# Optimization experiments

Measured on AMD Instinct MI355X. Metric: run time of the kernel, lower is better.

## Reference

```python
"""Hybrid parallel-head-group backbone layer for a flow-matching latent generator.

Inputs:  x (BATCH, SEQ, D_MODEL) noisy latent tokens on a GRID_W-wide raster grid,
         c (BATCH, D_MODEL) conditioning vector, ctx (BATCH, CTX_LEN, D_MODEL) context
         prefix tokens, c_ctx (D_MODEL,) learned context modulation vector, plus weights.
Output:  (BATCH, SEQ, D_MODEL) latent stream after DEPTH layers and a final RMSNorm.

Each layer: adaLN-modulated RMSNorm -> one combined input projection whose columns feed
two parallel head groups (8 Fourier channel groups: real part of the 2-D DFT over
(positions, channels); 8 bidirectional RWKV-7 heads) -> concatenation -> one output
projection -> gated residual; then adaLN-modulated RMSNorm -> gated MLP with a centred
3x3 depthwise grid convolution -> gated residual. Context tokens use the same weights,
are modulated by c_ctx and read only context tokens; latent RWKV scans start from the
final context scan states of their own direction.
"""
import jax
import jax.numpy as jnp
from jax import lax

D_MODEL = 1024
BATCH = 8
SEQ = 2048
DEPTH = 1

CTX_LEN = 256
GRID_W = 64
FOURIER_W = 512
FOURIER_GROUPS = 8
RWKV_W = D_MODEL - FOURIER_W
HEAD = 64
N_HEADS = RWKV_W // HEAD
N_DIR = 2
DECAY_RANK = 64
ICLR_RANK = 64
GATE_RANK = 128
D_FF = 2816
RWKV_PROJ_W = 3 * RWKV_W + N_DIR * DECAY_RANK + N_DIR * ICLR_RANK + GATE_RANK
PROJ_W = FOURIER_W + RWKV_PROJ_W
NORM_EPS = 1e-6
GN_EPS = 64e-5
KK_EPS = 1e-12


def rms_norm(x, g):
    xf = x.astype(jnp.float32)
    y = xf * lax.rsqrt(jnp.mean(xf * xf, axis=-1, keepdims=True) + NORM_EPS)
    return (y * g.astype(jnp.float32)).astype(x.dtype)


def modulate(h, shift, scale):
    return h * (1 + scale) + shift


def conv1d_centred(u, w):
    up = jnp.pad(u, ((0, 0), (1, 1), (0, 0)))
    return up[:, :-2] * w[0] + up[:, 1:-1] * w[1] + up[:, 2:] * w[2]


def conv2d_grid(u, w, rows):
    b, t, ch = u.shape
    g = u.reshape(b, rows, GRID_W, ch)
    y = lax.conv_general_dilated(g, w[:, :, None, :].astype(u.dtype), (1, 1), "SAME",
                                 dimension_numbers=("NHWC", "HWIO", "NHWC"),
                                 feature_group_count=ch)
    return y.reshape(b, t, ch)


def fourier_mix(u, g):
    b, t, _ = u.shape
    uf = u.astype(jnp.float32).reshape(b, t, FOURIER_GROUPS, FOURIER_W // FOURIER_GROUPS)
    y = jnp.fft.fft2(uf, axes=(1, 3), norm="ortho").real
    return rms_norm(y.reshape(b, t, FOURIER_W), g).astype(u.dtype)


def rwkv_inputs(u, conv_w, w0, w2, a0, a2, k_k, k_a):
    b, t, _ = u.shape
    rkv = conv1d_centred(u[..., :3 * RWKV_W], conv_w)
    r, k, v = jnp.split(rkv, 3, axis=-1)
    o = 3 * RWKV_W
    wd = u[..., o:o + N_DIR * DECAY_RANK].reshape(b, t, N_DIR, DECAY_RANK)
    o += N_DIR * DECAY_RANK
    ad = u[..., o:o + N_DIR * ICLR_RANK].reshape(b, t, N_DIR, ICLR_RANK)
    o += N_DIR * ICLR_RANK
    gd = u[..., o:]
    w_lora = (w0 + jnp.einsum("btdr,drc->btdc", jnp.tanh(wd), w2)).astype(jnp.float32)
    decay = jnp.exp(-jnp.exp(-jax.nn.softplus(-w_lora) - 0.5))
    a = jax.nn.sigmoid((a0 + jnp.einsum("btdr,drc->btdc", ad, a2)).astype(jnp.float32))
    kk = (k * k_k).astype(jnp.float32).reshape(b, t, N_HEADS, HEAD)
    kk = kk * lax.rsqrt(jnp.sum(kk * kk, axis=-1, keepdims=True) + KK_EPS)
    kk = kk.reshape(b, t, RWKV_W)
    kd = k.astype(jnp.float32)[:, :, None] * (1 + (a - 1) * k_a)
    return r, kd, v, kk, a, decay, gd


def _heads_time_major(x2):
    d, b, t, _ = x2.shape
    return x2.astype(jnp.float32).reshape(d, b, t, N_HEADS, HEAD).transpose(2, 0, 1, 3, 4)


def shared_dirs(x):
    return _heads_time_major(jnp.stack([x, jnp.flip(x, axis=1)], axis=0))


def per_dir(x):
    return _heads_time_major(jnp.stack([x[:, :, 0], jnp.flip(x[:, :, 1], axis=1)], axis=0))


def merge_dirs(y):
    y = y.transpose(1, 2, 0, 3, 4)
    return y[0] + jnp.flip(y[1], axis=1)


def rwkv_scan(prep, state0, readout):
    r, kd, v, kk, a, decay, _ = prep
    xs = (shared_dirs(r), per_dir(kd), shared_dirs(v), shared_dirs(kk), per_dir(a), per_dir(decay))

    def step(s, inp):
        r_t, k_t, v_t, kk_t, a_t, w_t = inp
        sa = jnp.einsum("dbhij,dbhj->dbhi", s, kk_t)
        s = (s * w_t[..., None, :] - sa[..., :, None] * (kk_t * a_t)[..., None, :]
             + v_t[..., :, None] * k_t[..., None, :])
        y = jnp.einsum("dbhij,dbhj->dbhi", s, r_t) if readout else None
        return s, y

    return lax.scan(step, state0, xs)


def rwkv_output(y, prep, g2, r_k, gn_g, gn_b):
    r, kd, v, _, _, _, gd = prep
    b, t = r.shape[:2]
    mu = jnp.mean(y, axis=-1, keepdims=True)
    var = jnp.mean(jnp.square(y - mu), axis=-1, keepdims=True)
    yn = ((y - mu) * lax.rsqrt(var + GN_EPS)).reshape(b, t, RWKV_W)
    yn = yn * gn_g.astype(jnp.float32) + gn_b.astype(jnp.float32)
    rh = r.astype(jnp.float32).reshape(b, t, N_HEADS, HEAD)
    vh = v.astype(jnp.float32).reshape(b, t, N_HEADS, HEAD)
    kdh = kd.reshape(b, t, N_DIR, N_HEADS, HEAD)
    bonus = jnp.einsum("bthn,btdhn,hn->bth", rh, kdh, r_k.astype(jnp.float32))[..., None] * vh
    gate = jax.nn.sigmoid(gd.astype(jnp.float32)) @ g2.astype(jnp.float32)
    return (yn + bonus.reshape(b, t, RWKV_W)) * gate


def token_mixer(h, hc, w_in, conv_w, w0, w2, a0, a2, g2, k_k, k_a, r_k, gn_g, gn_b,
                f_g, w_out, ctx_out):
    u = h @ w_in
    uc = hc @ (w_in if ctx_out else w_in[:, FOURIER_W:])
    uc_r = uc[..., FOURIER_W:] if ctx_out else uc
    prep_l = rwkv_inputs(u[..., FOURIER_W:], conv_w, w0, w2, a0, a2, k_k, k_a)
    prep_c = rwkv_inputs(uc_r, conv_w, w0, w2, a0, a2, k_k, k_a)
    state0 = jnp.zeros((N_DIR, hc.shape[0], N_HEADS, HEAD, HEAD), jnp.float32)
    state_c, y_c = rwkv_scan(prep_c, state0, ctx_out)
    _, y_l = rwkv_scan(prep_l, state_c, True)
    rw_l = rwkv_output(merge_dirs(y_l), prep_l, g2, r_k, gn_g, gn_b).astype(h.dtype)
    out = jnp.concatenate([fourier_mix(u[..., :FOURIER_W], f_g).astype(h.dtype), rw_l], axis=-1) @ w_out
    out_c = None
    if ctx_out:
        rw_c = rwkv_output(merge_dirs(y_c), prep_c, g2, r_k, gn_g, gn_b).astype(hc.dtype)
        out_c = jnp.concatenate([fourier_mix(uc[..., :FOURIER_W], f_g).astype(hc.dtype), rw_c], axis=-1) @ w_out
    return out, out_c


def conv_ffn(h, w_up, conv_w, conv_b, w_down, rows):
    u = h @ w_up
    if rows is None:
        u = conv1d_centred(u, conv_w[1]) + conv_b
    else:
        u = conv2d_grid(u, conv_w, rows) + conv_b
    gate, val = jnp.split(u, 2, axis=-1)
    return (jax.nn.silu(gate) * val) @ w_down


def setup_inputs(seed: int = 0) -> dict:
    key = jax.random.key(seed)
    ks = jax.random.split(key, 27)
    L, D, C, F2 = DEPTH, D_MODEL, RWKV_W, 2 * D_FF

    def nrm(i, shape, s=1.0):
        return s * jax.random.normal(ks[i], shape, jnp.float32)

    def near_one(i, shape):
        return 1.0 + nrm(i, shape, 0.05)

    centre3 = jnp.zeros((3,), jnp.float32).at[1].set(1.0)
    centre33 = jnp.zeros((3, 3), jnp.float32).at[1, 1].set(1.0)
    return {
        "x": nrm(0, (BATCH, SEQ, D)),
        "c": nrm(1, (BATCH, D)),
        "ctx": nrm(2, (BATCH, CTX_LEN, D)),
        "c_ctx": nrm(3, (D,)),
        "ada_w": nrm(4, (L, D, 6 * D), 0.5 * D ** -0.5),
        "ada_b": nrm(5, (L, 6 * D), 0.02),
        "norm1_g": near_one(6, (L, D)),
        "norm2_g": near_one(7, (L, D)),
        "w_in": nrm(8, (L, D, PROJ_W), D ** -0.5),
        "rwkv_conv_w": centre3[None, :, None] + nrm(9, (L, 3, 3 * C), 0.1),
        "decay_w0": -1.0 + nrm(10, (L, N_DIR, C), 1.5),
        "decay_w2": nrm(11, (L, N_DIR, DECAY_RANK, C), 0.1 * DECAY_RANK ** -0.5),
        "iclr_a0": nrm(12, (L, N_DIR, C), 0.5),
        "iclr_a2": nrm(13, (L, N_DIR, ICLR_RANK, C), 0.1 * ICLR_RANK ** -0.5),
        "gate_g2": nrm(14, (L, GATE_RANK, C), GATE_RANK ** -0.5),
        "k_k": 0.85 + nrm(15, (L, C), 0.05),
        "k_a": near_one(16, (L, C)),
        "r_k": nrm(17, (L, N_HEADS, HEAD), 0.1),
        "gn_g": near_one(18, (L, C)),
        "gn_b": nrm(19, (L, C), 0.02),
        "fourier_g": near_one(20, (L, FOURIER_W)),
        "w_out": nrm(21, (L, D, D), D ** -0.5),
        "ffn_w_up": nrm(22, (L, D, F2), D ** -0.5),
        "ffn_conv_w": centre33[None, :, :, None] + nrm(23, (L, 3, 3, F2), 0.1),
        "ffn_conv_b": nrm(24, (L, F2), 0.02),
        "ffn_w_down": nrm(25, (L, D_FF, D), D_FF ** -0.5),
        "final_g": near_one(26, (D,)),
    }


def reference(x, c, ctx, c_ctx, ada_w, ada_b, norm1_g, norm2_g, w_in, rwkv_conv_w,
              decay_w0, decay_w2, iclr_a0, iclr_a2, gate_g2, k_k, k_a, r_k, gn_g, gn_b,
              fourier_g, w_out, ffn_w_up, ffn_conv_w, ffn_conv_b, ffn_w_down, final_g):
    rows = x.shape[1] // GRID_W
    for l in range(DEPTH):
        last = l == DEPTH - 1
        mod_x = jax.nn.silu(c) @ ada_w[l] + ada_b[l]
        mod_c = jax.nn.silu(c_ctx) @ ada_w[l] + ada_b[l]
        sh1, sc1, g1, sh2, sc2, g2 = [m[:, None, :] for m in jnp.split(mod_x, 6, axis=-1)]
        sh1c, sc1c, g1c, sh2c, sc2c, g2c = jnp.split(mod_c, 6, axis=-1)

        h = modulate(rms_norm(x, norm1_g[l]), sh1, sc1)
        hc = modulate(rms_norm(ctx, norm1_g[l]), sh1c, sc1c)
        y, yc = token_mixer(h, hc, w_in[l], rwkv_conv_w[l], decay_w0[l], decay_w2[l],
                            iclr_a0[l], iclr_a2[l], gate_g2[l], k_k[l], k_a[l], r_k[l],
                            gn_g[l], gn_b[l], fourier_g[l], w_out[l], not last)
        x = x + g1 * y
        h = modulate(rms_norm(x, norm2_g[l]), sh2, sc2)
        x = x + g2 * conv_ffn(h, ffn_w_up[l], ffn_conv_w[l], ffn_conv_b[l], ffn_w_down[l], rows)
        if not last:
            ctx = ctx + g1c * yc
            hc = modulate(rms_norm(ctx, norm2_g[l]), sh2c, sc2c)
            ctx = ctx + g2c * conv_ffn(hc, ffn_w_up[l], ffn_conv_w[l], ffn_conv_b[l],
                                       ffn_w_down[l], None)
    return rms_norm(x, final_g)
```

## Files before the change

### kernel.hip

```cpp
#include <hip/hip_runtime.h>
#include <cstdio>
#include <cstdint>
#ifndef PROBE_DUP
#define PROBE_DUP 0
#endif
#ifndef PROBE_VAR
#define PROBE_VAR 0
#endif
#define REPS(k) for (int rep_ = 0; rep_ < ((PROBE_DUP == (k)) ? 2 : 1); ++rep_)

namespace pg8 {
#define PG8_LAS __attribute__((address_space(3)))
typedef unsigned short bf16_t;
typedef short bf16x8 __attribute__((ext_vector_type(8)));
typedef float f32x4 __attribute__((ext_vector_type(4)));
typedef unsigned u32x4 __attribute__((ext_vector_type(4)));
constexpr int BM = 256, BK = 64, HALF = 128, HTB = HALF * BK * 2, STAGE_BYTES = 8 * HTB, NXCD = 8, WGM = 8;

__host__ __device__ __forceinline__ int lds_byte(int r, int c) { const int st = (r >> 4) * 2 + (c >> 5), rr = r & 15, cc = c & 31, ob = rr * 64 + cc * 2; return st * 1024 + (ob ^ (((ob >> 9) & 1) << 5)); }
__host__ __device__ __forceinline__ void stage_rc(int b, int& R, int& C) { const int st = b / 1024, sb = b % 1024, swz = sb ^ (((sb >> 9) & 1) << 5); R = (st >> 1) * 16 + swz / 64; C = (st & 1) * 32 + (swz % 64) / 2; }
__host__ __device__ __forceinline__ int perm32(int rho) { const int n = rho >> 4, i = rho & 15; return 8 * (i >> 2) + 4 * n + (i & 3); }

struct Unit { int pm, pn, aux; };
struct Gemm { const bf16_t* A; const bf16_t* Bt; int M, N, K, lda, ldb; int ksplit; long adelta; };

struct StaticOrder {
    int nM, nN, nwg, G, c;
    __host__ __device__ void init(int M, int N, int G_, int c_) { nM = M / BM; nN = N / BM; nwg = nM * nN; G = G_; c = c_; }
    __host__ __device__ bool next(int i, Unit& u) const {
        const long L = (long)i * G + c; if (L >= nwg) return false;
        int wgid = (int)L; { const int q = nwg / NXCD, r = nwg % NXCD, xcd = wgid % NXCD, off = wgid / NXCD; wgid = (xcd < r ? xcd * (q + 1) : r * (q + 1) + (xcd - r) * q) + off; }
        const int nig = WGM * nN, gid = wgid / nig, fm = gid * WGM, gsz = (nM - fm) < WGM ? (nM - fm) : WGM;
        u.pm = fm + ((wgid % nig) % gsz); u.pn = (wgid % nig) / gsz; u.aux = 0; return true;
    }
    __device__ __forceinline__ const char* aptr(const Gemm& g, const Unit& u) const { return (const char*)g.A + (size_t)u.pm * BM * g.lda * 2; }
    __device__ __forceinline__ const char* bptr(const Gemm& g, const Unit& u) const { return (const char*)g.Bt + (size_t)u.pn * BM * g.ldb * 2; }
    __device__ __forceinline__ void a_ready(const Unit&) const {}
    __device__ __forceinline__ void done(const Unit&) const {}
};
struct DftOrder {
    int G, c;
    __device__ bool next(int i, Unit& u) const { const int L = i * G + c; if (L >= 256) return false; u.aux = L >> 7; const int r = L & 127; u.pn = r & 15; u.pm = r >> 4; return true; }
    __device__ __forceinline__ const char* aptr(const Gemm& g, const Unit& u) const { return (const char*)g.A + ((size_t)u.pm * BM * g.lda + (size_t)u.aux * 1024) * 2; }
    __device__ __forceinline__ const char* bptr(const Gemm& g, const Unit& u) const { return (const char*)g.Bt + ((size_t)u.pn * BM * g.ldb + (u.pm >= 4 ? 2048 : 0) + (size_t)u.aux * 1024) * 2; }
    __device__ __forceinline__ void a_ready(const Unit&) const {}
    __device__ __forceinline__ void done(const Unit&) const {}
};

typedef __bf16 bf2_t __attribute__((ext_vector_type(2)));
typedef float f2_t __attribute__((ext_vector_type(2)));
__device__ __forceinline__ unsigned cvt_pk_bf16(float lo, float hi) { const f2_t f = {lo, hi}; const bf2_t b = __builtin_convertvector(f, bf2_t); return __builtin_bit_cast(unsigned, b); }

struct EpiBf16 {
    static constexpr bool PERM = true, AFTER_DRAIN = false;
    bf16_t* O; int ldc; bool skip;
    __device__ __forceinline__ void operator()(const f32x4 (&acc)[2][2][4][2], const Unit& u, int wr, int wc, int fr, int fq) const {
        const int row0 = u.pm * BM + wr * 64 + fr; const int col0 = u.pn * BM + wc * 32 + 8 * fq;
        if (skip) { if (acc[0][0][0][0][0] == 12345.678f) O[0] = 1; return; }
#pragma unroll
        for (int ai = 0; ai < 2; ++ai)
#pragma unroll
            for (int m = 0; m < 4; ++m) { bf16_t* rowp = O + (size_t)(row0 + ai * HALF + m * 16) * ldc + col0;
#pragma unroll
                for (int bj = 0; bj < 2; ++bj) { const f32x4 v0 = acc[ai][bj][m][0], v1 = acc[ai][bj][m][1];
                    u32x4 w; w.x = cvt_pk_bf16(v0[0], v0[1]); w.y = cvt_pk_bf16(v0[2], v0[3]); w.z = cvt_pk_bf16(v1[0], v1[1]); w.w = cvt_pk_bf16(v1[2], v1[3]);
                    *(u32x4*)(rowp + bj * HALF) = w; } }
    }
};
struct EpiU {
    static constexpr bool PERM = true, AFTER_DRAIN = false;
    bf16_t* Uf; bf16_t* Ur;
    __device__ __forceinline__ void operator()(const f32x4 (&acc)[2][2][4][2], const Unit& u, int wr, int wc, int fr, int fq) const {
        bf16_t* base; int ldc, colt;
        if (u.pn < 2) { if (u.pm >= 64) return; base = Uf; ldc = 512; colt = u.pn * BM; } else { base = Ur; ldc = 2048; colt = (u.pn - 2) * BM; }
        const int row0 = u.pm * BM + wr * 64 + fr; const int col0 = colt + wc * 32 + 8 * fq;
#pragma unroll
        for (int ai = 0; ai < 2; ++ai)
#pragma unroll
            for (int m = 0; m < 4; ++m) { bf16_t* rowp = base + (size_t)(row0 + ai * HALF + m * 16) * ldc + col0;
#pragma unroll
                for (int bj = 0; bj < 2; ++bj) { const f32x4 v0 = acc[ai][bj][m][0], v1 = acc[ai][bj][m][1];
                    u32x4 w; w.x = cvt_pk_bf16(v0[0], v0[1]); w.y = cvt_pk_bf16(v0[2], v0[3]); w.z = cvt_pk_bf16(v1[0], v1[1]); w.w = cvt_pk_bf16(v1[2], v1[3]);
                    *(u32x4*)(rowp + bj * HALF) = w; } }
    }
};
struct EpiYpart {
    static constexpr bool PERM = true, AFTER_DRAIN = false;
    bf16_t* O;
    __device__ __forceinline__ void operator()(const f32x4 (&acc)[2][2][4][2], const Unit& u, int wr, int wc, int fr, int fq) const {
        const int row0 = u.pm * BM + wr * 64 + fr; const int col0 = u.pn * BM + wc * 32 + 8 * fq; bf16_t* base = O + (size_t)u.aux * 2048 * 4096;
#pragma unroll
        for (int ai = 0; ai < 2; ++ai)
#pragma unroll
            for (int m = 0; m < 4; ++m) { bf16_t* rowp = base + (size_t)(row0 + ai * HALF + m * 16) * 4096 + col0;
#pragma unroll
                for (int bj = 0; bj < 2; ++bj) { const f32x4 v0 = acc[ai][bj][m][0], v1 = acc[ai][bj][m][1];
                    u32x4 w; w.x = cvt_pk_bf16(v0[0], v0[1]); w.y = cvt_pk_bf16(v0[2], v0[3]); w.z = cvt_pk_bf16(v1[0], v1[1]); w.w = cvt_pk_bf16(v1[2], v1[3]);
                    *(u32x4*)(rowp + bj * HALF) = w; } }
    }
};
struct EpiF32 {
    static constexpr bool PERM = false, AFTER_DRAIN = false;
    float* C; int ldc;
    __device__ __forceinline__ void operator()(const f32x4 (&acc)[2][2][4][2], const Unit& u, int wr, int wc, int fr, int fq) const {
        const int row0 = u.pm * BM + wr * 64 + fr, col0 = u.pn * BM + wc * 32 + 4 * fq;
#pragma unroll
        for (int ai = 0; ai < 2; ++ai)
#pragma unroll
            for (int m = 0; m < 4; ++m) { float* rowp = C + (size_t)(row0 + ai * HALF + m * 16) * ldc + col0;
#pragma unroll
                for (int bj = 0; bj < 2; ++bj)
#pragma unroll
                    for (int n = 0; n < 2; ++n) *(f32x4*)(rowp + bj * HALF + n * 16) = acc[ai][bj][m][n]; }
    }
};
struct EpiResid {
    static constexpr bool PERM = false, AFTER_DRAIN = false;
    const float* base; float* out; int ldc; const float* modb; const float* adab;
    __device__ __forceinline__ void operator()(const f32x4 (&acc)[2][2][4][2], const Unit& u, int wr, int wc, int fr, int fq) const {
        const int row0 = u.pm * BM + wr * 64 + fr, col0 = u.pn * BM + wc * 32 + 4 * fq;
        const int b = (u.pm * BM) >> 11;
        f32x4 gv[2][2];
#pragma unroll
        for (int bj = 0; bj < 2; ++bj)
#pragma unroll
            for (int n = 0; n < 2; ++n) gv[bj][n] = *(const f32x4*)(modb + (size_t)b * 6144 + col0 + bj * HALF + n * 16) + *(const f32x4*)(adab + col0 + bj * HALF + n * 16);
#pragma unroll
        for (int ai = 0; ai < 2; ++ai)
#pragma unroll
            for (int m = 0; m < 4; ++m) { const size_t off = (size_t)(row0 + ai * HALF + m * 16) * ldc + col0;
#pragma unroll
                for (int bj = 0; bj < 2; ++bj)
#pragma unroll
                    for (int n = 0; n < 2; ++n) { const f32x4 bs = *(const f32x4*)(base + off + bj * HALF + n * 16);
                        *(f32x4*)(out + off + bj * HALF + n * 16) = bs + gv[bj][n] * acc[ai][bj][m][n]; } }
    }
};


struct RowSumSq {
    unsigned* xbuf;
    unsigned* cnt;
    __device__ __forceinline__ void run(const f32x4 (&v)[2][2][4][2], const Unit& u, int wr, int wc, int fr, int fq, PG8_LAS unsigned char* lds, int wid, int lane) const {
        PG8_LAS float* P = (PG8_LAS float*)lds;
        PG8_LAS float* S = (PG8_LAS float*)(lds + 4096);
#pragma unroll
        for (int ai = 0; ai < 2; ++ai)
#pragma unroll
            for (int m = 0; m < 4; ++m) {
                float s = 0.f;
#pragma unroll
                for (int bj = 0; bj < 2; ++bj)
#pragma unroll
                    for (int n = 0; n < 2; ++n) { const f32x4 x = v[ai][bj][m][n]; s += (x[0] * x[0] + x[1] * x[1]) + (x[2] * x[2] + x[3] * x[3]); }
                s += __shfl_xor(s, 16); s += __shfl_xor(s, 32);
                if (fq == 0) P[(ai * HALF + wr * 64 + m * 16 + fr) * 4 + wc] = s;
            }
        asm volatile("s_waitcnt lgkmcnt(0)" ::: "memory"); __builtin_amdgcn_s_barrier(); asm volatile("" ::: "memory");
        const int row = wid * 32 + (lane & 31);
        if (lane < 32) {
            const float t = (P[row * 4 + 0] + P[row * 4 + 1]) + (P[row * 4 + 2] + P[row * 4 + 3]);
            __hip_atomic_store(xbuf + ((size_t)(u.pm * BM + row) * 4 + u.pn), __builtin_bit_cast(unsigned, t), __ATOMIC_RELAXED, __HIP_MEMORY_SCOPE_AGENT);
        }
        asm volatile("s_waitcnt vmcnt(0)" ::: "memory");
        if (lane == 0) __hip_atomic_fetch_add(cnt + 64 * u.pm, 1u, __ATOMIC_RELAXED, __HIP_MEMORY_SCOPE_AGENT);
        if (wid == 0) {
            unsigned spins = 0;
            while ((unsigned)__builtin_amdgcn_readfirstlane(__hip_atomic_load(cnt + 64 * u.pm, __ATOMIC_RELAXED, __HIP_MEMORY_SCOPE_AGENT)) < 32u) { __builtin_amdgcn_s_sleep(2); if (++spins > (1u << 22)) break; }
            __builtin_amdgcn_fence(__ATOMIC_ACQUIRE, "agent");
        }
        asm volatile("s_waitcnt vmcnt(0) lgkmcnt(0)" ::: "memory"); __builtin_amdgcn_s_barrier(); asm volatile("" ::: "memory");
        if (lane < 32) {
            const unsigned* slot = xbuf + (size_t)(u.pm * BM + row) * 4; float t = 0.f;
#pragma unroll
            for (int q = 0; q < 4; ++q) t += __builtin_bit_cast(float, __hip_atomic_load(slot + q, __ATOMIC_RELAXED, __HIP_MEMORY_SCOPE_AGENT));
            S[row] = t;
        }
        asm volatile("s_waitcnt lgkmcnt(0)" ::: "memory"); __builtin_amdgcn_s_barrier(); asm volatile("" ::: "memory");
    }
};
struct EpiResNormMod {
    static constexpr bool PERM = false, AFTER_DRAIN = true;
    const float* base; float* out; bf16_t* H; const float* modb; const float* adab; const float* ng; int goff, shoff, scoff; RowSumSq st;
    __device__ __forceinline__ void fused(f32x4 (&acc)[2][2][4][2], const Unit& u, int wr, int wc, int fr, int fq, PG8_LAS unsigned char* lds, int wid, int lane) const {
        const int row0 = u.pm * BM + wr * 64 + fr, col0 = u.pn * BM + wc * 32 + 4 * fq; const int b = (u.pm * BM) >> 11;
        const float* mb = modb + (size_t)b * 6144;
#pragma unroll
        for (int bj = 0; bj < 2; ++bj)
#pragma unroll
            for (int n = 0; n < 2; ++n) { const int c = col0 + bj * HALF + n * 16; const f32x4 gv = *(const f32x4*)(mb + goff + c) + *(const f32x4*)(adab + goff + c);
#pragma unroll
                for (int ai = 0; ai < 2; ++ai)
#pragma unroll
                    for (int m = 0; m < 4; ++m) acc[ai][bj][m][n] *= gv; }
#pragma unroll
        for (int ai = 0; ai < 2; ++ai)
#pragma unroll
          for (int mp = 0; mp < 4; mp += 2) {
            f32x4 rv[2][2][2];
#pragma unroll
            for (int m = 0; m < 2; ++m)
#pragma unroll
                for (int bj = 0; bj < 2; ++bj)
#pragma unroll
                    for (int n = 0; n < 2; ++n) rv[m][bj][n] = *(const f32x4*)(base + (size_t)(row0 + ai * HALF + (mp + m) * 16) * 1024 + col0 + bj * HALF + n * 16);
#pragma unroll
            for (int m = 0; m < 2; ++m) { const size_t off = (size_t)(row0 + ai * HALF + (mp + m) * 16) * 1024 + col0;
#pragma unroll
                for (int bj = 0; bj < 2; ++bj)
#pragma unroll
                    for (int n = 0; n < 2; ++n) acc[ai][bj][mp + m][n] += rv[m][bj][n];
                {
                    char* xp = (char*)out + (off - col0) * 4 + (size_t)u.pn * 1024 + (wc * 4 + fq) * 32; const int mm = mp + m;
                    u32x4 w0, w1;
                    w0.x = cvt_pk_bf16(acc[ai][0][mm][0][0], acc[ai][0][mm][0][1]); w0.y = cvt_pk_bf16(acc[ai][0][mm][0][2], acc[ai][0][mm][0][3]); w0.z = cvt_pk_bf16(acc[ai][0][mm][1][0], acc[ai][0][mm][1][1]); w0.w = cvt_pk_bf16(acc[ai][0][mm][1][2], acc[ai][0][mm][1][3]);
                    w1.x = cvt_pk_bf16(acc[ai][1][mm][0][0], acc[ai][1][mm][0][1]); w1.y = cvt_pk_bf16(acc[ai][1][mm][0][2], acc[ai][1][mm][0][3]); w1.z = cvt_pk_bf16(acc[ai][1][mm][1][0], acc[ai][1][mm][1][1]); w1.w = cvt_pk_bf16(acc[ai][1][mm][1][2], acc[ai][1][mm][1][3]);
                    *(u32x4*)xp = w0; *(u32x4*)(xp + 16) = w1; }
                asm volatile("" : "+v"(acc[ai][0][mp + m][0]), "+v"(acc[ai][0][mp + m][1]), "+v"(acc[ai][1][mp + m][0]), "+v"(acc[ai][1][mp + m][1])); }
            asm volatile("" ::: "memory"); }
        st.run(acc, u, wr, wc, fr, fq, lds, wid, lane);
        const PG8_LAS float* S = (const PG8_LAS float*)(lds + 4096);
#pragma unroll
        for (int bj = 0; bj < 2; ++bj)
#pragma unroll
            for (int n = 0; n < 2; ++n) { const int c = col0 + bj * HALF + n * 16;
                const f32x4 g = *(const f32x4*)(ng + c), sc = *(const f32x4*)(mb + scoff + c) + *(const f32x4*)(adab + scoff + c) + 1.f, sh = *(const f32x4*)(mb + shoff + c) + *(const f32x4*)(adab + shoff + c);
                const f32x4 gs = g * sc;
#pragma unroll
                for (int ai = 0; ai < 2; ++ai)
#pragma unroll
                    for (int m = 0; m < 4; ++m) { const int r = ai * HALF + wr * 64 + m * 16 + fr; const float rstd = 1.f / sqrtf(S[r] * (1.f / 1024.f) + 1e-6f);
                        const f32x4 y = acc[ai][bj][m][n] * rstd * gs + sh;
                        unsigned w0 = cvt_pk_bf16(y[0], y[1]), w1 = cvt_pk_bf16(y[2], y[3]);
                        typedef unsigned u32x2 __attribute__((ext_vector_type(2)));
                        *(u32x2*)(H + (size_t)(u.pm * BM + r) * 1024 + c) = (u32x2){w0, w1}; } }
    }
};
struct EpiResNorm {
    static constexpr bool PERM = false, AFTER_DRAIN = true;
    const float* base; float* out; const float* modb; const float* adab; const float* fg; int goff; RowSumSq st;
    __device__ __forceinline__ void fused(f32x4 (&acc)[2][2][4][2], const Unit& u, int wr, int wc, int fr, int fq, PG8_LAS unsigned char* lds, int wid, int lane) const {
        const int row0 = u.pm * BM + wr * 64 + fr, col0 = u.pn * BM + wc * 32 + 4 * fq; const int b = (u.pm * BM) >> 11;
        const float* mb = modb + (size_t)b * 6144;
#pragma unroll
        for (int bj = 0; bj < 2; ++bj)
#pragma unroll
            for (int n = 0; n < 2; ++n) { const int c = col0 + bj * HALF + n * 16; const f32x4 gv = *(const f32x4*)(mb + goff + c) + *(const f32x4*)(adab + goff + c);
#pragma unroll
                for (int ai = 0; ai < 2; ++ai)
#pragma unroll
                    for (int m = 0; m < 4; ++m) acc[ai][bj][m][n] *= gv; }
#pragma unroll
        for (int ai = 0; ai < 2; ++ai)
#pragma unroll
          for (int mp = 0; mp < 4; mp += 2) {
            u32x4 rw[2][2];
#pragma unroll
            for (int m = 0; m < 2; ++m) { const char* xp = (const char*)base + (size_t)(row0 + ai * HALF + (mp + m) * 16) * 4096 + (size_t)u.pn * 1024 + (wc * 4 + fq) * 32;
                rw[m][0] = *(const u32x4*)xp; rw[m][1] = *(const u32x4*)(xp + 16); }
#pragma unroll
            for (int m = 0; m < 2; ++m) {
#pragma unroll
                for (int bj = 0; bj < 2; ++bj) { const u32x4 w = rw[m][bj];
                    acc[ai][bj][mp + m][0] += (f32x4){__builtin_bit_cast(float, w.x << 16), __builtin_bit_cast(float, w.x & 0xffff0000u), __builtin_bit_cast(float, w.y << 16), __builtin_bit_cast(float, w.y & 0xffff0000u)};
                    acc[ai][bj][mp + m][1] += (f32x4){__builtin_bit_cast(float, w.z << 16), __builtin_bit_cast(float, w.z & 0xffff0000u), __builtin_bit_cast(float, w.w << 16), __builtin_bit_cast(float, w.w & 0xffff0000u)}; }
                asm volatile("" : "+v"(acc[ai][0][mp + m][0]), "+v"(acc[ai][0][mp + m][1]), "+v"(acc[ai][1][mp + m][0]), "+v"(acc[ai][1][mp + m][1])); }
            asm volatile("" ::: "memory"); }
        st.run(acc, u, wr, wc, fr, fq, lds, wid, lane);
        const PG8_LAS float* S = (const PG8_LAS float*)(lds + 4096);
#pragma unroll
        for (int bj = 0; bj < 2; ++bj)
#pragma unroll
            for (int n = 0; n < 2; ++n) { const int c = col0 + bj * HALF + n * 16; const f32x4 g = *(const f32x4*)(fg + c);
#pragma unroll
                for (int ai = 0; ai < 2; ++ai)
#pragma unroll
                    for (int m = 0; m < 4; ++m) { const int r = ai * HALF + wr * 64 + m * 16 + fr; const float rstd = 1.f / sqrtf(S[r] * (1.f / 1024.f) + 1e-6f);
                        __builtin_nontemporal_store(acc[ai][bj][m][n] * rstd * g, (f32x4*)(out + (size_t)(u.pm * BM + r) * 1024 + c)); } }
    }
};

template <class Epi, class Sched, bool ALIGN_EPI = false, bool SP2 = false>
__device__ __forceinline__ void gemm_phase(PG8_LAS unsigned char* lds, const Gemm g, const Sched& S, const Epi& E) {
    int tid_o = threadIdx.x; asm volatile("" : "+v"(tid_o));
    const int tid = tid_o, wid = __builtin_amdgcn_readfirstlane(tid >> 6), lane = tid & 63, wr = wid >> 2, wc = wid & 3, fr = lane & 15, fq = lane >> 4;
    const int K = g.K, nt = K / BK;
    unsigned voffA[2], voffB[2];
#pragma unroll
    for (int i = 0; i < 2; ++i) { int R, C; stage_rc(tid * 16 + i * 8192, R, C); const int Rb = Epi::PERM ? ((R & ~31) + perm32(R & 31)) : R;
        voffA[i] = (unsigned)(R * g.lda + C) * 2u; voffB[i] = (unsigned)(Rb * g.ldb + C) * 2u; }
    const size_t kstep = (size_t)(BK * 2);
    const size_t hstepA = (size_t)HALF * g.lda * 2, hstepB = (size_t)HALF * g.ldb * 2;
    const unsigned ldsw = (unsigned)wid * 1024u;
    const int aoff = lds_byte(wr * 64 + fr, fq * 8), boff = lds_byte(wc * 32 + fr, fq * 8);
#define PG8_SA(b, h) (((b) * 2 + (h)) * HTB)
#define PG8_SB(b, h) ((4 + (b) * 2 + (h)) * HTB)
#define PG8_STAGE(bufoff, gbase, voff) do { _Pragma("unroll") for (int _i = 0; _i < 2; ++_i) \
        __builtin_amdgcn_global_load_lds((const unsigned*)((const char*)(gbase) + (voff)[_i]), (PG8_LAS unsigned*)(lds + (bufoff) + ldsw + _i * 8192), 16, 0, 0); } while (0)
#define PG8_LDA(dst, b, h) do { _Pragma("unroll") for (int m = 0; m < 4; ++m) _Pragma("unroll") for (int k = 0; k < 2; ++k) dst[m][k] = *(const PG8_LAS bf16x8*)(lds + PG8_SA(b, h) + aoff + m * 2048 + k * 1024); } while (0)
#define PG8_LDB(dst, b, h) do { _Pragma("unroll") for (int n = 0; n < 2; ++n) _Pragma("unroll") for (int k = 0; k < 2; ++k) dst[n][k] = *(const PG8_LAS bf16x8*)(lds + PG8_SB(b, h) + boff + n * 2048 + k * 1024); } while (0)
#define PG8_MMA(ai, bj, At, Bt) do { __builtin_amdgcn_s_setprio(1); _Pragma("unroll") for (int m = 0; m < 4; ++m) _Pragma("unroll") for (int n = 0; n < 2; ++n) _Pragma("unroll") for (int k = 0; k < 2; ++k) \
        acc[ai][bj][m][n] = __builtin_amdgcn_mfma_f32_16x16x32_bf16(Bt[n][k], At[m][k], acc[ai][bj][m][n], 0, 0, 0); __builtin_amdgcn_s_setprio(0); } while (0)
#define PG8_WAIT_V(n) asm volatile("s_waitcnt vmcnt(" #n ")" ::: "memory")
#define PG8_WAIT_L(n) asm volatile("s_waitcnt lgkmcnt(" #n ")" ::: "memory")
#define PG8_BAR __builtin_amdgcn_s_barrier()
#define PG8_SCHED __builtin_amdgcn_sched_barrier(0)
    Unit cur, nxt; int ui = 0;
    if (!S.next(0, cur)) return;
    f32x4 acc[2][2][4][2];
#pragma unroll
    for (int a = 0; a < 2; ++a)
#pragma unroll
        for (int b = 0; b < 2; ++b)
#pragma unroll
            for (int m = 0; m < 4; ++m)
#pragma unroll
                for (int n = 0; n < 2; ++n) acc[a][b][m][n] = (f32x4){0.f, 0.f, 0.f, 0.f};
    bf16x8 At[4][2], B0[2][2], B1[2][2];
    const char* cA = S.aptr(g, cur); const char* cB = S.bptr(g, cur);
    S.a_ready(cur);
    if constexpr (SP2) {
        PG8_STAGE(PG8_SB(0, 0), cB, voffB); PG8_STAGE(PG8_SB(0, 1), cB + hstepB, voffB); PG8_STAGE(PG8_SA(0, 0), cA, voffA); PG8_STAGE(PG8_SA(0, 1), cA + hstepA, voffA);
        if (wr == 1) PG8_BAR;
        PG8_WAIT_V(2); PG8_BAR;
        PG8_STAGE(PG8_SB(1, 0), cB + kstep, voffB); PG8_STAGE(PG8_SA(1, 0), cA + kstep, voffA); PG8_STAGE(PG8_SB(1, 1), cB + hstepB + kstep, voffB);
        PG8_WAIT_V(6); PG8_BAR;
    } else {
        PG8_STAGE(PG8_SB(0, 0), cB, voffB); PG8_STAGE(PG8_SA(0, 0), cA, voffA); PG8_STAGE(PG8_SB(0, 1), cB + hstepB, voffB); PG8_STAGE(PG8_SA(0, 1), cA + hstepA, voffA);
        if (wr == 1) PG8_BAR;
        PG8_WAIT_V(4); PG8_BAR;
        PG8_STAGE(PG8_SB(1, 0), cB + kstep, voffB); PG8_STAGE(PG8_SA(1, 0), cA + kstep, voffA); PG8_STAGE(PG8_SB(1, 1), cB + hstepB + kstep, voffB);
        PG8_WAIT_V(6); PG8_BAR;
    }
    for (;;) {
        const bool has_next = S.next(ui + 1, nxt);
        const char* nA = has_next ? S.aptr(g, nxt) : cA; const char* nB = has_next ? S.bptr(g, nxt) : cB;
        for (int t = 0; t < nt; t += 2) {
            const bool last = (t == nt - 2);
            const long d1 = (g.ksplit > 0 && t + 1 >= g.ksplit) ? g.adelta : 0, d2 = (g.ksplit > 0 && !last && t + 2 >= g.ksplit) ? g.adelta : 0, d3 = (g.ksplit > 0 && !last && t + 3 >= g.ksplit) ? g.adelta : 0;
            const char* a1 = cA + (size_t)(t + 1) * kstep + d1;
            const char* a2 = (last ? nA : cA + (size_t)(t + 2) * kstep) + d2; const char* b2 = last ? nB : cB + (size_t)(t + 2) * kstep;
            const char* a3 = (last ? nA : cA + (size_t)(t + 2) * kstep) + kstep + d3; const char* b3 = b2 + kstep;
            if (last && has_next) S.a_ready(nxt);
            if constexpr (SP2) {
            PG8_LDB(B0, 0, 0); PG8_LDB(B1, 0, 1); PG8_SCHED; PG8_LDA(At, 0, 0); PG8_STAGE(PG8_SA(1, 1), a1 + hstepA, voffA);
            PG8_WAIT_V(8); PG8_WAIT_L(0); PG8_BAR; PG8_MMA(0, 0, At, B0); PG8_MMA(0, 1, At, B1); PG8_BAR; PG8_SCHED;
            PG8_LDA(At, 0, 1); PG8_STAGE(PG8_SB(0, 0), b2, voffB); PG8_STAGE(PG8_SB(0, 1), b2 + hstepB, voffB); PG8_STAGE(PG8_SA(0, 0), a2, voffA);
            PG8_WAIT_V(8); PG8_WAIT_L(0); PG8_BAR; PG8_MMA(1, 0, At, B0); PG8_MMA(1, 1, At, B1); PG8_BAR; PG8_SCHED;
            PG8_LDB(B0, 1, 0); PG8_LDB(B1, 1, 1); PG8_SCHED; PG8_LDA(At, 1, 0); PG8_STAGE(PG8_SA(0, 1), a2 + hstepA, voffA);
            PG8_WAIT_V(8); PG8_WAIT_L(0); PG8_BAR; PG8_MMA(0, 0, At, B0); PG8_MMA(0, 1, At, B1); PG8_BAR; PG8_SCHED;
            PG8_LDA(At, 1, 1); PG8_STAGE(PG8_SB(1, 0), b3, voffB); PG8_STAGE(PG8_SB(1, 1), b3 + hstepB, voffB); PG8_STAGE(PG8_SA(1, 0), a3, voffA);
            PG8_WAIT_V(8); PG8_WAIT_L(0); PG8_BAR; PG8_MMA(1, 0, At, B0); PG8_MMA(1, 1, At, B1); PG8_BAR; PG8_SCHED;
            } else {
            PG8_LDB(B0, 0, 0); PG8_SCHED; PG8_LDA(At, 0, 0); PG8_STAGE(PG8_SA(1, 1), a1 + hstepA, voffA);
            PG8_WAIT_L(8); PG8_BAR; PG8_WAIT_L(0); PG8_MMA(0, 0, At, B0); PG8_BAR; PG8_SCHED;
            PG8_LDB(B1, 0, 1); PG8_STAGE(PG8_SB(0, 0), b2, voffB);
            PG8_BAR; PG8_WAIT_L(0); PG8_MMA(0, 1, At, B1); PG8_BAR;
            PG8_LDA(At, 0, 1); PG8_STAGE(PG8_SA(0, 0), a2, voffA);
            PG8_BAR; PG8_WAIT_L(0); PG8_MMA(1, 0, At, B0); PG8_BAR; PG8_SCHED;
            PG8_STAGE(PG8_SB(0, 1), b2 + hstepB, voffB);
            PG8_WAIT_V(6); PG8_BAR; PG8_MMA(1, 1, At, B1); PG8_BAR;
            PG8_LDB(B0, 1, 0); PG8_SCHED; PG8_LDA(At, 1, 0); PG8_STAGE(PG8_SA(0, 1), a2 + hstepA, voffA);
            PG8_WAIT_L(8); PG8_BAR; PG8_WAIT_L(0); PG8_MMA(0, 0, At, B0); PG8_BAR; PG8_SCHED;
            PG8_LDB(B1, 1, 1); PG8_STAGE(PG8_SB(1, 0), b3, voffB);
            PG8_BAR; PG8_WAIT_L(0); PG8_MMA(0, 1, At, B1); PG8_BAR;
            PG8_LDA(At, 1, 1); PG8_STAGE(PG8_SA(1, 0), a3, voffA);
            PG8_BAR; PG8_WAIT_L(0); PG8_MMA(1, 0, At, B0); PG8_BAR; PG8_SCHED;
            PG8_STAGE(PG8_SB(1, 1), b3 + hstepB, voffB);
            PG8_WAIT_V(6); PG8_BAR; PG8_MMA(1, 1, At, B1); PG8_BAR;
            }
        }
        if constexpr (ALIGN_EPI) { if (wr == 0) PG8_BAR; }
        if constexpr (!Epi::AFTER_DRAIN) { E(acc, cur, wr, wc, fr, fq); S.done(cur); }
        if (!has_next) break;
#pragma unroll
        for (int a = 0; a < 2; ++a)
#pragma unroll
            for (int b = 0; b < 2; ++b)
#pragma unroll
                for (int m = 0; m < 4; ++m)
#pragma unroll
                    for (int n = 0; n < 2; ++n) acc[a][b][m][n] = (f32x4){0.f, 0.f, 0.f, 0.f};
        cur = nxt; cA = nA; cB = nB; ++ui;
        if constexpr (ALIGN_EPI) { if (wr == 1) PG8_BAR; }
    }
    PG8_WAIT_V(0);
    if constexpr (!ALIGN_EPI) { if (wr == 0) PG8_BAR; }
    PG8_BAR;
    if constexpr (Epi::AFTER_DRAIN) { E.fused(acc, cur, wr, wc, fr, fq, lds, wid, lane); S.done(cur); }
#undef PG8_SA
#undef PG8_SB
#undef PG8_STAGE
#undef PG8_LDA
#undef PG8_LDB
#undef PG8_MMA
#undef PG8_WAIT_V
#undef PG8_WAIT_L
#undef PG8_BAR
#undef PG8_SCHED
}
}

constexpr int NWAVES = 8;
constexpr int D = 1024, BATCH = 8, SEQ = 2048, CTXL = 256;
constexpr int MLAT = BATCH * SEQ;
constexpr int MCTX = BATCH * CTXL;
constexpr int MTOT = MLAT + MCTX;
constexpr int FW = 512, CW = 512, NH = 8, HD = 64;
constexpr int PROJ = 2432, PROJP = 2560;
constexpr int DFF = 2816, F2 = 5632;
constexpr int MODW = 6 * D;

constexpr size_t MiB = 1u << 20;
constexpr size_t WS_CTL = 0, CTL_ZERO_BYTES = 1 * MiB;
constexpr size_t WS_PTRS = 128 * 1024;
constexpr size_t WS_ALT = 480 * 1024;
constexpr size_t WS_MOD = 256 * 1024;
constexpr size_t WS_WOUT = 1 * MiB;
constexpr size_t WS_UR = 3 * MiB;
constexpr size_t WS_H = 75 * MiB;
constexpr size_t WS_WIN = 111 * MiB;
constexpr size_t WS_ADFT = 116 * MiB;
constexpr size_t WS_UF = 124 * MiB;
constexpr size_t WS_PQT = 140 * MiB;
constexpr size_t OUT_YF = 0;
constexpr size_t REC_BYTES = 10496, REC_BATCH = (size_t)144 * 8 * 2 * REC_BYTES;
constexpr size_t WS_REC06 = 75 * MiB, OUT_REC7 = 32 * MiB;
constexpr size_t WS_VD = 237 * MiB;
constexpr size_t OUT_SGD = 56 * MiB, OUT_COEF = 60 * MiB;
static_assert(WS_REC06 + 7 * REC_BATCH <= WS_VD && OUT_REC7 + REC_BATCH <= OUT_SGD && WS_VD + 18 * MiB <= 256 * MiB, "record regions");
constexpr size_t WS_W2T = 512 * 1024, WS_A2T = WS_W2T + 131072, WS_G2T = WS_A2T + 131072;
constexpr size_t WS_Y0 = 3 * MiB, WS_Y1 = 19 * MiB;
constexpr size_t WS_FN = 52 * MiB;
constexpr size_t WS_AR = 75 * MiB;
constexpr size_t WS_WUP = 35 * MiB;
constexpr size_t WS_WDN = 46 * MiB;
constexpr size_t WS_H2 = 3 * MiB;
constexpr size_t WS_XBUF = 156 * MiB;
constexpr size_t WS_U2 = 160 * MiB;
constexpr size_t WS_ACT = 52 * MiB;
constexpr size_t WS_END = 256 * MiB;
constexpr int CW_BAR = 4096;
constexpr int CW_MODCNT = 3840;
constexpr int CW_SEAM = 16384, SEAM_BANK = 4096;

constexpr int RING_BYTES = 131072;
constexpr int LDSCTL_OFF = RING_BYTES, MISC_OFF = LDSCTL_OFF + 320;
constexpr int LDS_BYTES = 147456;

#define LAS __attribute__((address_space(3)))
typedef unsigned short bf16;
typedef unsigned v4u __attribute__((ext_vector_type(4)));
typedef unsigned v2u __attribute__((ext_vector_type(2)));
typedef float f32x4 __attribute__((ext_vector_type(4)));
#define LDS_WAIT() asm volatile("s_waitcnt lgkmcnt(0)" ::: "memory")
__device__ __forceinline__ unsigned f2bf(float f) { unsigned u = __builtin_bit_cast(unsigned, f); return (u + 0x7fffu + ((u >> 16) & 1u)) >> 16; }
__device__ __forceinline__ unsigned pk2(float lo, float hi) { return f2bf(lo) | (f2bf(hi) << 16); }
__device__ __forceinline__ float bf2f(unsigned short b) { return __builtin_bit_cast(float, ((unsigned)b) << 16); }
__device__ __forceinline__ float bflo(unsigned w) { return __builtin_bit_cast(float, w << 16); }
__device__ __forceinline__ float bfhi(unsigned w) { return __builtin_bit_cast(float, w & 0xffff0000u); }
__device__ __forceinline__ float sigmoidf_(float x) { return 1.f / (1.f + __expf(-x)); }
__device__ __forceinline__ float wave_sum(float v) {
#pragma unroll
    for (int o = 1; o < 64; o <<= 1) v += __shfl_xor(v, o);
    return v;
}

#define XB_TMO      128
#define XB_XCNT(j)  (256  + 64 * (j))
#define XB_XSUB(j)  (1280 + 64 * (j))
#define XB_XGEN(j)  (2304 + 64 * (j))
#define XB_TOP      3328
#define XB_TOPGEN   3392
#define XCD_BAR_WORDS 3456
#define XB_SPIN_CAP (1u << 20)
__device__ __forceinline__ unsigned xb_ld(unsigned* p)              { return __hip_atomic_load(p, __ATOMIC_RELAXED, __HIP_MEMORY_SCOPE_AGENT); }
__device__ __forceinline__ unsigned xb_add(unsigned* p, unsigned v) { return __hip_atomic_fetch_add(p, v, __ATOMIC_RELAXED, __HIP_MEMORY_SCOPE_AGENT); }
__device__ __forceinline__ unsigned xb_xcc_id() { return (unsigned)__builtin_amdgcn_s_getreg((3 << 11) | 20) & 0xFu; }
#define XB_SPIN(cond, bar) do { unsigned _sp = 0; while (cond) { __builtin_amdgcn_s_sleep(1); \
    if ((++_sp & 255u) == 0u) { if (xb_ld(&(bar)[XB_TMO])) break; if (_sp > XB_SPIN_CAP) { atomicAdd(&(bar)[XB_TMO], 1u); break; } } } } while (0)
struct XcdBarrier { unsigned* bar; unsigned x; volatile LAS unsigned* st; };
__device__ __forceinline__ XcdBarrier xcd_barrier_post(unsigned* bar, volatile LAS unsigned* st) {
    XcdBarrier b; b.bar = bar; b.x = xb_xcc_id(); b.st = st;
    if (threadIdx.x == 0) (void)xb_add(&bar[XB_XCNT(b.x)], 1u);
    return b;
}
__device__ __forceinline__ void xcd_barrier_complete(unsigned* bar, unsigned x, unsigned& nloc, unsigned& nx) {
    const unsigned G = gridDim.x * gridDim.y * gridDim.z;
    unsigned sum, cnt, mine, sp = 0u;
    for (;;) {
        sum = 0u; cnt = 0u; mine = 0u;
#pragma unroll
        for (unsigned j = 0; j < 16; ++j) { const unsigned c = xb_ld(&bar[XB_XCNT(j)]); sum += c; cnt += (c > 0u) ? 1u : 0u; mine = (j == x) ? c : mine; }
        if (sum == G) break;
        __builtin_amdgcn_s_sleep(1);
        if ((++sp & 255u) == 0u) { if (xb_ld(&bar[XB_TMO])) break; if (sp > XB_SPIN_CAP) { atomicAdd(&bar[XB_TMO], 1u); break; } }
    }
    nloc = mine > 0u ? mine : 1u; nx = cnt > 0u ? cnt : 1u;
}
__device__ __forceinline__ void xcd_barrier(const XcdBarrier& b) {
    asm volatile("s_waitcnt vmcnt(0)" ::: "memory");
    __syncthreads();
    if (threadIdx.x == 0) {
        unsigned* bar = b.bar;
        __builtin_amdgcn_s_waitcnt(0);
        unsigned nloc = b.st[0], nx = b.st[1];
        if (nloc == 0u) { xcd_barrier_complete(bar, b.x, nloc, nx); b.st[0] = nloc; b.st[1] = nx; }
        const unsigned old = xb_add(&bar[XB_XSUB(b.x)], 1u);
        const unsigned gen = old / nloc;
        if (old + 1u == (gen + 1u) * nloc) {
            __builtin_amdgcn_fence(__ATOMIC_RELEASE, "agent");
            asm volatile("s_waitcnt vmcnt(0)" ::: "memory");
            const unsigned og = xb_add(&bar[XB_TOP], 1u);
            const unsigned tg = og / nx;
            if (og + 1u == (tg + 1u) * nx) xb_add(&bar[XB_TOPGEN], 1u);
            else XB_SPIN(xb_ld(&bar[XB_TOPGEN]) == tg, bar);
            __builtin_amdgcn_fence(__ATOMIC_ACQUIRE, "agent");
            xb_add(&bar[XB_XGEN(b.x)], 1u);
            asm volatile("s_waitcnt vmcnt(0)" ::: "memory");
        } else {
            XB_SPIN(xb_ld(&bar[XB_XGEN(b.x)]) == gen, bar);
            __builtin_amdgcn_fence(__ATOMIC_ACQUIRE, "agent");
            asm volatile("s_waitcnt vmcnt(0)" ::: "memory");
        }
    }
    __syncthreads();
}

__device__ __forceinline__ void transpose_item(const float* W, int K, int N, bf16* WT, int row_off, LAS float* scr, int item, int lane) {
    const int nblk = N / 32, kb = item / nblk, nb = item % nblk, k0 = 64 * kb, n0 = 32 * nb;
    f32x4 v[8];
#pragma unroll
    for (int i = 0; i < 8; ++i) v[i] = *(const f32x4*)(W + (size_t)(k0 + (lane >> 3) + 8 * i) * N + n0 + 4 * (lane & 7));
#pragma unroll
    for (int i = 0; i < 8; ++i) { LAS float* d = scr + ((lane >> 3) + 8 * i) * 33 + 4 * (lane & 7); d[0] = v[i].x; d[1] = v[i].y; d[2] = v[i].z; d[3] = v[i].w; }
    LDS_WAIT(); asm volatile("" ::: "memory");
    const int c = lane & 7;
#pragma unroll
    for (int j = 0; j < 4; ++j) { const int n = (lane >> 3) + 8 * j; const LAS float* s = scr + (8 * c) * 33 + n;
        v4u o; o.x = pk2(s[0 * 33], s[1 * 33]); o.y = pk2(s[2 * 33], s[3 * 33]); o.z = pk2(s[4 * 33], s[5 * 33]); o.w = pk2(s[6 * 33], s[7 * 33]);
        *(v4u*)(WT + (size_t)(row_off + n0 + n) * K + k0 + 8 * c) = o; }
    LDS_WAIT(); asm volatile("" ::: "memory");
}

__device__ __forceinline__ void norm_mod_row(const float* xrow, const float* g, const float* modrow, const float* adab, int shoff, int scoff, bf16* orow, int lane) {
    f32x4 v[4]; float s = 0.f;
#pragma unroll
    for (int j = 0; j < 4; ++j) { v[j] = __builtin_nontemporal_load((const f32x4*)(xrow + 4 * lane + 256 * j)); s += (v[j].x * v[j].x + v[j].y * v[j].y) + (v[j].z * v[j].z + v[j].w * v[j].w); }
    const float rstd = 1.f / sqrtf(wave_sum(s) * (1.f / D) + 1e-6f);
#pragma unroll
    for (int j = 0; j < 4; ++j) { const int c = 4 * lane + 256 * j;
        const f32x4 gg = *(const f32x4*)(g + c);
        const f32x4 sc = *(const f32x4*)(modrow + scoff + c) + *(const f32x4*)(adab + scoff + c);
        const f32x4 sh = *(const f32x4*)(modrow + shoff + c) + *(const f32x4*)(adab + shoff + c);
        const f32x4 y = (v[j] * rstd * gg) * (sc + 1.f) + sh;
        v2u o; o.x = pk2(y.x, y.y); o.y = pk2(y.z, y.w);
        *(v2u*)(orow + c) = o; }
}


__device__ __forceinline__ float sigm_fast(float x) { return __builtin_amdgcn_rcpf(1.f + __builtin_amdgcn_exp2f(-1.442695041f * x)); }
__device__ __forceinline__ float tanh_fast(float x) { return 1.f - 2.f * __builtin_amdgcn_rcpf(1.f + __builtin_amdgcn_exp2f(2.885390082f * x)); }
template <int K> __device__ __forceinline__ float dpp_shr(float x) { return __builtin_bit_cast(float, __builtin_amdgcn_update_dpp(0, __builtin_bit_cast(int, x), 0x110 | K, 0xf, 0xf, true)); }
template <int C> __device__ __forceinline__ float dpp_ctl(float x) { return __builtin_bit_cast(float, __builtin_amdgcn_update_dpp(0, __builtin_bit_cast(int, x), C, 0xf, 0xf, true)); }
template <int K> __device__ __forceinline__ float dpp_shl(float x) { return __builtin_bit_cast(float, __builtin_amdgcn_update_dpp(0, __builtin_bit_cast(int, x), 0x100 | K, 0xf, 0xf, true)); }
__device__ __forceinline__ pg8::bf16x8 pack8(const float (&a)[4], const float (&b)[4]) {
    v4u w; w.x = pg8::cvt_pk_bf16(a[0], a[1]); w.y = pg8::cvt_pk_bf16(a[2], a[3]); w.z = pg8::cvt_pk_bf16(b[0], b[1]); w.w = pg8::cvt_pk_bf16(b[2], b[3]); return __builtin_bit_cast(pg8::bf16x8, w); }
__device__ __forceinline__ pg8::bf16x8 dop4(const f32x4 v) { v4u w; w.x = pg8::cvt_pk_bf16(v[0], v[1]); w.y = pg8::cvt_pk_bf16(v[2], v[3]); w.z = 0u; w.w = 0u; return __builtin_bit_cast(pg8::bf16x8, w); }
#define GRAM(Xf, Yf) __builtin_amdgcn_mfma_f32_16x16x32_bf16(Xf[1], Yf[1], __builtin_amdgcn_mfma_f32_16x16x32_bf16(Xf[0], Yf[0], z4, 0, 0, 0), 0, 0, 0)
__device__ __forceinline__ unsigned char* recbase(unsigned char* ws, unsigned char* outb, int b) {
    return b < 7 ? ws + WS_REC06 + (size_t)b * REC_BATCH : outb + OUT_REC7;
}

struct Args { const float* in[27]; float* out; unsigned char* ws; };

__global__ void __launch_bounds__(NWAVES * 64, 2) fwd_kernel(Args args) {
    extern __shared__ __attribute__((aligned(16))) unsigned char lds_raw[];
    LAS unsigned char* lds = (LAS unsigned char*)lds_raw;
    volatile LAS unsigned* MISC = (volatile LAS unsigned*)(lds + MISC_OFF);
    const int tid0 = threadIdx.x, wave = __builtin_amdgcn_readfirstlane(tid0 >> 6);
    const int G = gridDim.x, bx = blockIdx.x;
    const int gw = bx * NWAVES + wave, NGW = G * NWAVES;
    const int NGT = G * NWAVES * 64;
#define PHASE_VARS int tid = threadIdx.x; asm volatile("" : "+v"(tid)); const int lane = tid & 63; const int gt = bx * (NWAVES * 64) + tid; (void)lane; (void)gt;
    unsigned* ctl = (unsigned*)(args.ws + WS_CTL);
    unsigned char* const P_ws = args.ws; float* const P_outp = args.out;
#define P_outb ((unsigned char*)P_outp)
#define P_modb ((float*)(P_ws + WS_MOD))
#define TABP(k) ((const float*)(const __attribute__((address_space(1))) float*)(((const unsigned long long*)(P_ws + WS_PTRS))[k]))

    for (int u = tid0; u < (LDS_BYTES - LDSCTL_OFF) / 4; u += NWAVES * 64) ((LAS unsigned*)(lds + LDSCTL_OFF))[u] = 0u;
    __syncthreads();
    XcdBarrier bar = xcd_barrier_post(ctl + CW_BAR, MISC + 8);
#define GRID_BAR() xcd_barrier(bar)

#define MOD_GEMV(IT0, IT1) \
        for (int it = (IT0) + gw; it < (IT1); it += NGW) {     \
            const int cb = it >> 5, kc = it & 31, k0 = kc * 32, n0 = cb * 256 + lane * 4; \
            float sb[9]; \
            _Pragma("unroll") for (int b = 0; b < 9; ++b) { const float cv = (b < 8) ? args.in[1][b * D + k0 + (lane & 31)] : args.in[3][k0 + (lane & 31)]; sb[b] = cv / (1.f + __expf(-cv)); } \
            f32x4 acc[9]; \
            _Pragma("unroll") for (int b = 0; b < 9; ++b) acc[b] = (f32x4){0.f, 0.f, 0.f, 0.f}; \
            _Pragma("unroll") for (int kk = 0; kk < 32; ++kk) { \
                const f32x4 wv = *(const f32x4*)(args.in[4] + (size_t)(k0 + kk) * MODW + n0); \
                _Pragma("unroll") for (int b = 0; b < 9; ++b) { const float s = __builtin_bit_cast(float, __builtin_amdgcn_readlane(__builtin_bit_cast(int, sb[b]), kk)); acc[b] += wv * s; } \
            } \
            _Pragma("unroll") for (int b = 0; b < 9; ++b) { float* p = P_modb + b * MODW + n0; atomicAdd(p, acc[b].x); atomicAdd(p + 1, acc[b].y); atomicAdd(p + 2, acc[b].z); atomicAdd(p + 3, acc[b].w); } \
        }
    {
        PHASE_VARS
        unsigned* modcnt = ctl + CW_MODCNT;
        MOD_GEMV(0, 8 * 32)
        asm volatile("s_waitcnt vmcnt(0)" ::: "memory");
        __syncthreads();
        if (tid == 0 && bx * NWAVES < 256) { __builtin_amdgcn_fence(__ATOMIC_RELEASE, "agent"); asm volatile("s_waitcnt vmcnt(0)" ::: "memory"); const int mine = (bx * NWAVES < 256) ? ((256 - bx * NWAVES) < NWAVES ? (256 - bx * NWAVES) : NWAVES) : 0;
            __hip_atomic_fetch_add(modcnt, (unsigned)mine, __ATOMIC_RELAXED, __HIP_MEMORY_SCOPE_AGENT); }
        LAS float* scr = (LAS float*)(lds + wave * 16384);
        bf16* WinT = (bf16*)(P_ws + WS_WIN);
        constexpr int I_IN = (D / 64) * (PROJ / 32);
        for (int it = gw; it < I_IN; it += NGW) transpose_item(args.in[8], D, PROJ, WinT, 0, scr, it, lane);
        for (int i = gt; i < (PROJP - PROJ) * D / 8; i += NGT) *(v4u*)(WinT + (size_t)PROJ * D + (size_t)i * 8) = (v4u){0u, 0u, 0u, 0u};
        {
            bf16* W2T = (bf16*)(P_ws + WS_W2T); bf16* A2T = (bf16*)(P_ws + WS_A2T); bf16* G2T = (bf16*)(P_ws + WS_G2T);
            for (int i = gt; i < 2 * CW * 64; i += NGT) { const int d = i >> 15, c = (i >> 6) & 511, rr = i & 63;
                W2T[i] = (bf16)f2bf(args.in[11][(size_t)(d * 64 + rr) * CW + c]); A2T[i] = (bf16)f2bf(args.in[13][(size_t)(d * 64 + rr) * CW + c]); }
            for (int i = gt; i < CW * 128; i += NGT) { const int c = i >> 7, q = i & 127; G2T[i] = (bf16)f2bf(args.in[14][(size_t)q * CW + c]); }
        }
        if (bx == 0 && tid < 27) ((const float**)(P_ws + WS_PTRS))[tid] = args.in[tid];
        __syncthreads();
        LAS float* tab = (LAS float*)lds;
        for (int m = tid; m < 2048; m += NWAVES * 64) { float sn, cs; sincospif((float)m * (1.f / 1024.f), &sn, &cs); tab[2 * m] = cs; tab[2 * m + 1] = sn; }
        __syncthreads();
        bf16* Adft = (bf16*)(P_ws + WS_ADFT);
        const float sc = 0.00276213586400995f;
        for (int i = gt; i < 2048 * 256; i += NGT) {
            const int r = i >> 8, ch = i & 255, t0 = ch * 8, k = r & 1023; const bool isS = r >= 1024;
            float v[8];
#pragma unroll
            for (int j = 0; j < 8; ++j) { const int m = (k * (t0 + j)) & 2047; v[j] = (isS ? tab[2 * m + 1] : tab[2 * m]) * sc; }
            v4u o; o.x = pk2(v[0], v[1]); o.y = pk2(v[2], v[3]); o.z = pk2(v[4], v[5]); o.w = pk2(v[6], v[7]);
            *(v4u*)(Adft + (size_t)r * 2048 + (size_t)ch * 8) = o;
        }
        if (tid == 0) { unsigned spins = 0;
            while (__hip_atomic_load(modcnt, __ATOMIC_RELAXED, __HIP_MEMORY_SCOPE_AGENT) < 256u) { __builtin_amdgcn_s_sleep(2); if (++spins > (1u << 22)) break; }
            __builtin_amdgcn_fence(__ATOMIC_ACQUIRE, "agent");
            asm volatile("s_waitcnt vmcnt(0)" ::: "memory"); }
        __syncthreads();
        {
            const float* const P_x = args.in[0];
            const float* const P_ctx = args.in[2];
            const float* const P_ada_b = args.in[5];
            const float* const P_norm1_g = args.in[6];
            bf16* Hb = (bf16*)(P_ws + WS_H);
            for (int row = gw; row < MTOT; row += NGW) {
                const float* xr = row < MLAT ? P_x + (size_t)row * D : P_ctx + (size_t)(row - MLAT) * D;
                const int mb = row < MLAT ? (row >> 11) : 8;
                norm_mod_row(xr, P_norm1_g, P_modb + (size_t)mb * MODW, P_ada_b, 0, D, Hb + (size_t)row * D, lane);
            }
        }
    }
    GRID_BAR();

    REPS(10)
    {
        PHASE_VARS
        const float* const P_w_in = TABP(8);
        pg8::Gemm g{(const bf16*)(P_ws + WS_H), (const bf16*)(P_ws + WS_WIN), MTOT, PROJP, D, D, D, 0, 0}; pg8::StaticOrder S; S.init(MTOT, PROJP, G, bx);
        pg8::EpiU E{(bf16*)(P_ws + WS_UF), (bf16*)(P_ws + WS_UR)};
        pg8::gemm_phase<pg8::EpiU, pg8::StaticOrder, true, true>(lds, g, S, E);
    }
    GRID_BAR();

    REPS(1)
    {
        PHASE_VARS
        const int g = lane >> 4, n = lane & 15;
        const bf16* U = (const bf16*)(P_ws + WS_UF); bf16* PQt = (bf16*)(P_ws + WS_PQT);
        LAS float* twt = (LAS float*)(lds + 132096);
        if (tid < 64) { float sn, cs; sincospif((float)tid * (1.f / 32.f), &sn, &cs); twt[2 * tid] = cs; twt[2 * tid + 1] = sn; }
        __syncthreads();
        pg8::bf16x8 tw[8][2];
#pragma unroll
        for (int lt = 0; lt < 8; ++lt)
#pragma unroll
            for (int ks = 0; ks < 2; ++ks) { float v[8];
#pragma unroll
                for (int i = 0; i < 8; ++i) { const int l = 16 * (lt & 3) + n, c = 32 * ks + 8 * g + i; v[i] = twt[2 * ((l * c) & 63) + (lt >> 2)]; }
                v4u w; w.x = pg8::cvt_pk_bf16(v[0], v[1]); w.y = pg8::cvt_pk_bf16(v[2], v[3]); w.z = pg8::cvt_pk_bf16(v[4], v[5]); w.w = pg8::cvt_pk_bf16(v[6], v[7]); tw[lt][ks] = __builtin_bit_cast(pg8::bf16x8, w); }
        LAS unsigned short* stg = (LAS unsigned short*)(lds + wave * 16384);
        for (int it = gw; it < BATCH * 8 * 32; it += NGW) {
            const int tb = it & 31, gq = (it >> 5) & 7, b = it >> 8;
#pragma unroll
            for (int tt = 0; tt < 4; ++tt) {
                const bf16* ur = U + (size_t)(b * SEQ + tb * 64 + tt * 16 + n) * FW + gq * 64 + 8 * g;
                const pg8::bf16x8 b0 = *(const pg8::bf16x8*)ur, b1 = *(const pg8::bf16x8*)(ur + 32);
#pragma unroll
                for (int lt = 0; lt < 8; ++lt) {
                    f32x4 acc = __builtin_amdgcn_mfma_f32_16x16x32_bf16(tw[lt][0], b0, (f32x4){0.f, 0.f, 0.f, 0.f}, 0, 0, 0);
                    acc = __builtin_amdgcn_mfma_f32_16x16x32_bf16(tw[lt][1], b1, acc, 0, 0, 0);
#pragma unroll
                    for (int e = 0; e < 4; ++e) stg[(16 * lt + 4 * g + e) * 64 + tt * 16 + n] = (unsigned short)f2bf(acc[e]);
                }
                asm volatile("" ::: "memory");
            }
            LDS_WAIT(); asm volatile("" ::: "memory");
            {
                float alt = 0.f;
#pragma unroll
                for (int q = 0; q < 8; ++q) { const v4u w = *(const LAS v4u*)(stg + lane * 64 + q * 8);
                    alt += (bflo(w.x) - bfhi(w.x)) + (bflo(w.y) - bfhi(w.y)) + (bflo(w.z) - bfhi(w.z)) + (bflo(w.w) - bfhi(w.w)); }
                atomicAdd((float*)(P_ws + WS_ALT) + b * 512 + gq * 64 + lane, alt);
            }
            bf16* pbase = PQt + (size_t)(b * 512 + gq * 64) * 4096 + tb * 64;
#pragma unroll
            for (int q = 0; q < 16; ++q) { const int ch = q * 64 + lane, rw = ch >> 3, cc = ch & 7;
                const v4u w = *(const LAS v4u*)(stg + rw * 64 + cc * 8);
                *(v4u*)(pbase + (size_t)(rw & 63) * 4096 + (rw >> 6) * 2048 + cc * 8) = w; }
            LDS_WAIT(); asm volatile("" ::: "memory");
        }
    }
    GRID_BAR();

    REPS(11)
    {
        PHASE_VARS
        pg8::Gemm g{(const bf16*)(P_ws + WS_ADFT), (const bf16*)(P_ws + WS_PQT), 2048, 4096, 1024, 2048, 4096, 0, 0}; pg8::DftOrder S{G, bx};
        pg8::EpiYpart E{(bf16*)(P_outb + OUT_YF)};
        pg8::gemm_phase<pg8::EpiYpart, pg8::DftOrder, true, true>(lds, g, S, E);
    }
    GRID_BAR();

    REPS(2)
    {
        PHASE_VARS
        const bool nost = (PROBE_DUP == 2 && (PROBE_VAR == 1 || PROBE_VAR == 5) && rep_ == 1), nold = (PROBE_DUP == 2 && PROBE_VAR == 5 && rep_ == 1);
        const int h = bx & 7, nhb = G >> 3, hb = bx >> 3;
        const bf16* Ur = (const bf16*)(P_ws + WS_UR);
        constexpr int WROW = 144;
        LAS unsigned char* WL = lds;
        LAS float* CWL = (LAS float*)(lds + 36864);
        LAS float* PRL = (LAS float*)(lds + 36864 + 2304);
        constexpr int TS = 20, TT = 64 * TS;
        LAS unsigned short* tl = (LAS unsigned short*)(lds + 40960 + wave * 8192);
        {
            const float* const P_rconv_w = TABP(9);
            const float* const P_decay_w0 = TABP(10);
            const float* const P_iclr_a0 = TABP(12);
            const float* const P_k_k = TABP(15);
            const float* const P_k_a = TABP(16);
            const float* const P_r_k = TABP(17);
            const bf16* W2T = (const bf16*)(P_ws + WS_W2T); const bf16* A2T = (const bf16*)(P_ws + WS_A2T);
            for (int i = tid; i < 4 * 64 * 8; i += NWAVES * 64) {
                const int pc = i & 7, ch = (i >> 3) & 63, td = i >> 9, typ = td >> 1, d = td & 1;
                const bf16* srcp = (typ ? A2T : W2T) + ((size_t)(d * CW + h * 64 + ch)) * 64 + pc * 8;
                *(LAS v4u*)(WL + (td * 64 + ch) * WROW + pc * 16) = *(const v4u*)srcp;
            }
            for (int i = tid; i < 9 * 64; i += NWAVES * 64) { const int ch = i & 63, ta = i >> 6, tap = ta / 3, a = ta - tap * 3; CWL[i] = P_rconv_w[tap * 1536 + a * CW + h * 64 + ch]; }
            for (int i = tid; i < 7 * 64; i += NWAVES * 64) { const int ch = i & 63, p = i >> 6;
                const float v = p == 0 ? P_decay_w0[h * 64 + ch] : p == 1 ? P_decay_w0[CW + h * 64 + ch] : p == 2 ? P_iclr_a0[h * 64 + ch] : p == 3 ? P_iclr_a0[CW + h * 64 + ch]
                              : p == 4 ? P_k_k[h * 64 + ch] : p == 5 ? P_k_a[h * 64 + ch] : P_r_k[h * 64 + ch];
                PRL[i] = v; }
        }
        __syncthreads();
        for (int bi = hb * NWAVES + wave; bi < BATCH * 144; bi += nhb * NWAVES) {
            int ln = lane; asm volatile("" : "+v"(ln)); ln &= 63;
            const int g = ln >> 4, n = ln & 15, rowD0 = 4 * g;
            const int b = bi / 144, sc = bi - b * 144;
            const bool lat = sc >= 16;
            const int t0 = lat ? (sc - 16) * 16 : sc * 16, T = lat ? SEQ : CTXL, rowbase = lat ? b * SEQ : MLAT + b * CTXL;
            const int t = t0 + n, row = rowbase + t;
            const bf16* ur = nold ? Ur + (size_t)(ln & 15) * 2048 + 4096 : Ur + (size_t)row * 2048;
            const int om = (t > 0) ? -2048 : 0, op = (t < T - 1) ? 2048 : 0; const float m0 = (t > 0) ? 1.f : 0.f, m2 = (t < T - 1) ? 1.f : 0.f;
            v2u cu[3][4][3];
#pragma unroll
            for (int a = 0; a < 3; ++a)
#pragma unroll
                for (int ct = 0; ct < 4; ++ct) { const int col = a * CW + h * 64 + 16 * ct + 4 * g;
                    cu[a][ct][0] = *(const v2u*)(ur + om + col); cu[a][ct][1] = *(const v2u*)(ur + col); cu[a][ct][2] = *(const v2u*)(ur + op + col); }
            v4u wraw[2][2]; pg8::bf16x8 bad[2][2];
#pragma unroll
            for (int d = 0; d < 2; ++d)
#pragma unroll
                for (int ks = 0; ks < 2; ++ks) { wraw[d][ks] = *(const v4u*)(ur + 1536 + d * 64 + 32 * ks + 8 * g); bad[d][ks] = *(const pg8::bf16x8*)(ur + 1664 + d * 64 + 32 * ks + 8 * g); }
            f32x4 accw[2][4], acca[2][4];
#pragma unroll
            for (int d = 0; d < 2; ++d) {
#pragma unroll
                for (int ct = 0; ct < 4; ++ct) { accw[d][ct] = (f32x4){0.f, 0.f, 0.f, 0.f}; acca[d][ct] = (f32x4){0.f, 0.f, 0.f, 0.f}; }
#pragma unroll
                for (int ks = 0; ks < 2; ++ks) {
                    const v4u wr_ = wraw[d][ks]; v4u wt;
                    wt.x = pg8::cvt_pk_bf16(tanh_fast(bflo(wr_.x)), tanh_fast(bfhi(wr_.x))); wt.y = pg8::cvt_pk_bf16(tanh_fast(bflo(wr_.y)), tanh_fast(bfhi(wr_.y)));
                    wt.z = pg8::cvt_pk_bf16(tanh_fast(bflo(wr_.z)), tanh_fast(bfhi(wr_.z))); wt.w = pg8::cvt_pk_bf16(tanh_fast(bflo(wr_.w)), tanh_fast(bfhi(wr_.w)));
                    const pg8::bf16x8 bwd = __builtin_bit_cast(pg8::bf16x8, wt);
#pragma unroll
                    for (int ct = 0; ct < 4; ++ct) {
                        const LAS unsigned char* wp = WL + (d * 64 + 16 * ct + n) * WROW + (32 * ks + 8 * g) * 2;
                        accw[d][ct] = __builtin_amdgcn_mfma_f32_16x16x32_bf16(*(const LAS pg8::bf16x8*)wp, bwd, accw[d][ct], 0, 0, 0);
                        acca[d][ct] = __builtin_amdgcn_mfma_f32_16x16x32_bf16(*(const LAS pg8::bf16x8*)(wp + 128 * WROW), bad[d][ks], acca[d][ct], 0, 0, 0);
                    }
                }
            }
            float Rv[4][4], Kv[4][4], Vv[4][4];
#pragma unroll
            for (int a = 0; a < 3; ++a)
#pragma unroll
                for (int ct = 0; ct < 4; ++ct) {
                    const int cb = a * 64 + 16 * ct + 4 * g;
                    const v2u u0 = cu[a][ct][0], u1 = cu[a][ct][1], u2 = cu[a][ct][2];
                    const f32x4 c0 = *(const LAS f32x4*)(CWL + cb) * m0, c1 = *(const LAS f32x4*)(CWL + 192 + cb), c2 = *(const LAS f32x4*)(CWL + 384 + cb) * m2;
                    const float x0 = c0.x * bflo(u0.x) + c1.x * bflo(u1.x) + c2.x * bflo(u2.x);
                    const float x1 = c0.y * bfhi(u0.x) + c1.y * bfhi(u1.x) + c2.y * bfhi(u2.x);
                    const float x2 = c0.z * bflo(u0.y) + c1.z * bflo(u1.y) + c2.z * bflo(u2.y);
                    const float x3 = c0.w * bfhi(u0.y) + c1.w * bfhi(u1.y) + c2.w * bfhi(u2.y);
                    if (a == 0) { Rv[ct][0] = x0; Rv[ct][1] = x1; Rv[ct][2] = x2; Rv[ct][3] = x3; }
                    else if (a == 1) { Kv[ct][0] = x0; Kv[ct][1] = x1; Kv[ct][2] = x2; Kv[ct][3] = x3; }
                    else { Vv[ct][0] = x0; Vv[ct][1] = x1; Vv[ct][2] = x2; Vv[ct][3] = x3; }
                }
            float KKv[4][4]; float ss = 0.f;
#pragma unroll
            for (int ct = 0; ct < 4; ++ct) { const f32x4 kkp = *(const LAS f32x4*)(PRL + 4 * 64 + 16 * ct + 4 * g);
                KKv[ct][0] = Kv[ct][0] * kkp.x; KKv[ct][1] = Kv[ct][1] * kkp.y; KKv[ct][2] = Kv[ct][2] * kkp.z; KKv[ct][3] = Kv[ct][3] * kkp.w;
#pragma unroll
                for (int e = 0; e < 4; ++e) ss += KKv[ct][e] * KKv[ct][e]; }
            ss += __shfl_xor(ss, 16); ss += __shfl_xor(ss, 32);
            { const float rs = 1.f / sqrtf(ss + 1e-12f);
#pragma unroll
              for (int ct = 0; ct < 4; ++ct)
#pragma unroll
                  for (int e = 0; e < 4; ++e) KKv[ct][e] *= rs; }
#pragma unroll
            for (int ct = 0; ct < 4; ++ct)
#pragma unroll
                for (int e = 0; e < 4; e += 2) { const unsigned vp_ = pg8::cvt_pk_bf16(Vv[ct][e], Vv[ct][e + 1]); tl[2 * TT + (16 * ct + 4 * g + e) * TS + n] = (unsigned short)vp_; tl[2 * TT + (16 * ct + 4 * g + e + 1) * TS + n] = (unsigned short)(vp_ >> 16); }
            LDS_WAIT(); asm volatile("" ::: "memory");
            {
                unsigned char* vd = P_ws + WS_VD + ((size_t)bi * 8 + h) * 2048;
#pragma unroll
                for (int it = 0; it < 4; ++it) { const v2u w = *(const LAS v2u*)(tl + 2 * TT + (16 * it + n) * TS + 4 * g); if (!nost) __builtin_nontemporal_store(w, (v2u*)(vd + it * 512 + ln * 8)); }
            }
            float cpart = 0.f;
#pragma unroll 1
            for (int d = 0; d < 2; ++d) {
                unsigned char* rec = recbase(P_ws, P_outb, b) + ((size_t)(sc * 8 + h) * 2 + d) * REC_BYTES;
                f32x4 aw[4], aa[4];
#pragma unroll
                for (int ct = 0; ct < 4; ++ct) {
#pragma unroll
                    for (int e = 0; e < 4; ++e) { aw[ct][e] = d ? accw[1][ct][e] : accw[0][ct][e]; aa[ct][e] = d ? acca[1][ct][e] : acca[0][ct][e]; } }
                pg8::bf16x8 Qf[2], Pf[2], Ktf[2], Btf[2];
#pragma unroll
                for (int m = 0; m < 2; ++m) {
                    float Qv[2][4], Pv[2][4], Ktv[2][4], Btv[2][4];
#pragma unroll
                    for (int cc = 0; cc < 2; ++cc) {
                        const int ct = 2 * m + cc, cb = 16 * ct + 4 * g;
                        const f32x4 w0p = *(const LAS f32x4*)(PRL + d * 64 + cb), a0p = *(const LAS f32x4*)(PRL + (2 + d) * 64 + cb), kap = *(const LAS f32x4*)(PRL + 5 * 64 + cb), rkp = *(const LAS f32x4*)(PRL + 6 * 64 + cb);
                        float GGv[4];
#pragma unroll
                        for (int e = 0; e < 4; ++e) {
                            const float av = sigm_fast(a0p[e] + aa[ct][e]);
                            const float kd = Kv[ct][e] * (1.f + (av - 1.f) * kap[e]), bd = KKv[ct][e] * av;
                            const float lw = -0.875038532f * sigm_fast(w0p[e] + aw[ct][e]);
                            cpart += Rv[ct][e] * kd * rkp[e];
                            float pre = lw; pre += dpp_shr<1>(pre); pre += dpp_shr<2>(pre); pre += dpp_shr<4>(pre); pre += dpp_shr<8>(pre);
                            float tot = lw; tot += dpp_ctl<0xB1>(tot); tot += dpp_ctl<0x4E>(tot); tot += dpp_ctl<0x141>(tot); tot += dpp_ctl<0x140>(tot);
                            const float cs = d ? (tot - pre + lw) : pre;
                            const float E = __builtin_amdgcn_exp2f(cs), Ei = __builtin_amdgcn_exp2f(-cs), Ex = __builtin_amdgcn_exp2f(cs - lw), gg = __builtin_amdgcn_exp2f(tot);
                            Qv[cc][e] = KKv[ct][e] * Ex; Pv[cc][e] = Rv[ct][e] * E; Ktv[cc][e] = kd * Ei; Btv[cc][e] = bd * Ei; GGv[e] = gg;
                            const int ch = 16 * ct + 4 * g + e;
                            { const unsigned kb_ = pg8::cvt_pk_bf16(Ktv[cc][e] * gg, -Btv[cc][e] * gg); tl[ch * TS + n] = (unsigned short)kb_; tl[TT + ch * TS + n] = (unsigned short)(kb_ >> 16); }
                        }
                        if (n == 0) *(LAS f32x4*)((LAS unsigned char*)tl + 7680 + 64 * ct + ln) = (f32x4){GGv[0], GGv[1], GGv[2], GGv[3]};
                        asm volatile("" ::: "memory");
                    }
                    Qf[m] = pack8(Qv[0], Qv[1]); Pf[m] = pack8(Pv[0], Pv[1]); Ktf[m] = pack8(Ktv[0], Ktv[1]); Btf[m] = pack8(Btv[0], Btv[1]);
                }
                if (!nost) { __builtin_nontemporal_store(Qf[0], (pg8::bf16x8*)(rec + ln * 16)); __builtin_nontemporal_store(Qf[1], (pg8::bf16x8*)(rec + 1024 + ln * 16));
                __builtin_nontemporal_store(Pf[0], (pg8::bf16x8*)(rec + 2048 + ln * 16)); __builtin_nontemporal_store(Pf[1], (pg8::bf16x8*)(rec + 3072 + ln * 16)); }
                const f32x4 z4 = (f32x4){0.f, 0.f, 0.f, 0.f};
                f32x4 AkT = GRAM(Ktf, Qf), Mm = GRAM(Qf, Btf), Mt = GRAM(Btf, Qf), BkT = GRAM(Ktf, Pf), BbT = GRAM(Btf, Pf);
                f32x4 R1;
#pragma unroll
                for (int e = 0; e < 4; ++e) {
                    const int rw = rowD0 + e;
                    const bool rb4c = d ? (rw > n) : (rw < n), cb4r = d ? (n > rw) : (n < rw), eq = (rw == n);
                    AkT[e] = rb4c ? AkT[e] : 0.f; Mm[e] = cb4r ? Mm[e] : 0.f; Mt[e] = rb4c ? Mt[e] : 0.f;
                    BkT[e] = (rb4c || eq) ? BkT[e] : 0.f; BbT[e] = (rb4c || eq) ? BbT[e] : 0.f;
                    R1[e] = (eq ? 1.f : 0.f) - Mt[e];
                }
                const pg8::bf16x8 oM = dop4(Mm), oMt = dop4(Mt);
                const f32x4 M2 = __builtin_amdgcn_mfma_f32_16x16x32_bf16(oMt, oM, z4, 0, 0, 0), Mt2 = __builtin_amdgcn_mfma_f32_16x16x32_bf16(oM, oMt, z4, 0, 0, 0);
                const pg8::bf16x8 oM2 = dop4(M2), oMt2 = dop4(Mt2);
                const f32x4 M4 = __builtin_amdgcn_mfma_f32_16x16x32_bf16(oMt2, oM2, z4, 0, 0, 0), Mt4 = __builtin_amdgcn_mfma_f32_16x16x32_bf16(oM2, oMt2, z4, 0, 0, 0);
                const pg8::bf16x8 oM4 = dop4(M4), oMt4 = dop4(Mt4);
                const f32x4 M8 = __builtin_amdgcn_mfma_f32_16x16x32_bf16(oMt4, oM4, z4, 0, 0, 0);
                const f32x4 R2 = __builtin_amdgcn_mfma_f32_16x16x32_bf16(oM2, dop4(R1), R1, 0, 0, 0);
                const f32x4 R3 = __builtin_amdgcn_mfma_f32_16x16x32_bf16(oM4, dop4(R2), R2, 0, 0, 0);
                const f32x4 Tt = __builtin_amdgcn_mfma_f32_16x16x32_bf16(dop4(M8), dop4(R3), R3, 0, 0, 0);
                { v4u ma; ma.x = pg8::cvt_pk_bf16(AkT[0], AkT[1]); ma.y = pg8::cvt_pk_bf16(AkT[2], AkT[3]); ma.z = pg8::cvt_pk_bf16(Tt[0], Tt[1]); ma.w = pg8::cvt_pk_bf16(Tt[2], Tt[3]);
                  if (!nost) __builtin_nontemporal_store(ma, (v4u*)(rec + 8192 + ln * 16));
                  v4u mb; mb.x = pg8::cvt_pk_bf16(BkT[0], BkT[1]); mb.y = pg8::cvt_pk_bf16(BkT[2], BkT[3]); mb.z = pg8::cvt_pk_bf16(-BbT[0], -BbT[1]); mb.w = pg8::cvt_pk_bf16(-BbT[2], -BbT[3]);
                  if (!nost) __builtin_nontemporal_store(mb, (v4u*)(rec + 9216 + ln * 16)); }
                LDS_WAIT(); asm volatile("" ::: "memory");
#pragma unroll
                for (int jt = 0; jt < 4; ++jt) { const v2u k2 = *(const LAS v2u*)(tl + (16 * jt + n) * TS + 4 * g), b2 = *(const LAS v2u*)(tl + TT + (16 * jt + n) * TS + 4 * g);
                    if (!nost) __builtin_nontemporal_store((v4u){k2.x, k2.y, b2.x, b2.y}, (v4u*)(rec + 4096 + jt * 1024 + ln * 16)); }
                if (ln < 16 && !nost) *(f32x4*)(rec + 10240 + ln * 16) = *(const LAS f32x4*)((const LAS unsigned char*)tl + 7680 + ln * 16);
                LDS_WAIT(); asm volatile("" ::: "memory");
            }
            if (lat) {
                int ln2 = lane; asm volatile("" : "+v"(ln2)); ln2 &= 63;
                const int g2_ = ln2 >> 4, row2 = rowbase + t0 + (ln2 & 15);
                const bf16* ur2 = Ur + (size_t)row2 * 2048;
                cpart += __shfl_xor(cpart, 16); cpart += __shfl_xor(cpart, 32);
                if (g2_ == 0 && !nost) ((float*)(P_outb + OUT_COEF))[(size_t)row2 * 8 + h] = cpart;
                if (!nost) {
                    const v2u sgw = *(const v2u*)(ur2 + 1792 + 16 * h + 4 * g2_);
                    bf16* sg = (bf16*)(P_outb + OUT_SGD) + (size_t)row2 * 128 + 16 * h + 4 * g2_;
                    *(v2u*)sg = (v2u){pg8::cvt_pk_bf16(sigm_fast(bflo(sgw.x)), sigm_fast(bfhi(sgw.x))), pg8::cvt_pk_bf16(sigm_fast(bflo(sgw.y)), sigm_fast(bfhi(sgw.y)))};
                }
            }
        }
    }
    GRID_BAR();

    REPS(3)
    {
        PHASE_VARS
        const bool pvA = (PROBE_DUP == 3 && PROBE_VAR == 2 && rep_ == 1), pvB = (PROBE_DUP == 3 && (PROBE_VAR == 3 || PROBE_VAR == 4) && rep_ == 1), pvC = (PROBE_DUP == 3 && PROBE_VAR == 4 && rep_ == 1);
        if (bx < 2 * BATCH * NH) {
            constexpr int SLOT = 12544, DEPTH = 8;
            const int d = bx >> 6, b = (bx >> 3) & 7, h = bx & 7;
            const unsigned char* rbase = recbase(P_ws, P_outb, b) + ((size_t)h * 2 + d) * REC_BYTES;
            const unsigned char* vbase = P_ws + WS_VD + (((size_t)b * 144) * 8 + h) * 2048;
#define RB_SC(step_) (d == 0 ? (step_) : ((step_) < 16 ? 15 - (step_) : 159 - (step_)))
#define RB_BAR() do { asm volatile("" ::: "memory"); __builtin_amdgcn_s_barrier(); asm volatile("" ::: "memory"); } while (0)
            if (wave >= 4) {
                const int w = wave - 4;
#define RB_ISSUE(step_) do { const int sc_ = RB_SC(step_); LAS unsigned char* sl_ = lds + ((step_) & (DEPTH - 1)) * SLOT; \
                    const unsigned char* rec_ = rbase + (size_t)sc_ * (16 * REC_BYTES); const unsigned char* vd_ = vbase + (size_t)sc_ * (8 * 2048); \
                    _Pragma("unroll") for (int q_ = 0; q_ < 3; ++q_) { const int id_ = w + 4 * q_; \
                        const unsigned char* src_ = (id_ < 10) ? rec_ + id_ * 1024 : vd_ + (id_ - 10) * 1024; \
                        LAS unsigned char* dst_ = sl_ + ((id_ < 10) ? id_ * 1024 : 10496 + (id_ - 10) * 1024); \
                        __builtin_amdgcn_global_load_lds((const unsigned*)(src_ + lane * 16), (LAS unsigned*)dst_, 16, 0, 0); } \
                    if (w == 0) __builtin_amdgcn_global_load_lds((const unsigned*)(rec_ + 10240 + lane * 4), (LAS unsigned*)(sl_ + 10240), 4, 0, 0); } while (0)
#define RB_WAIT6() do { if (w == 0) asm volatile("s_waitcnt vmcnt(20)" ::: "memory"); else asm volatile("s_waitcnt vmcnt(15)" ::: "memory"); } while (0)
                if (!pvB) { for (int s = 0; s < DEPTH - 1; ++s) RB_ISSUE(s);
                RB_WAIT6(); }
                RB_BAR();
                for (int s = 0; s < 144; ++s) {
                    if (!pvB) { if (s + DEPTH - 1 < 144) { RB_ISSUE(s + DEPTH - 1); RB_WAIT6(); }
                    else asm volatile("s_waitcnt vmcnt(0)" ::: "memory"); }
                    if (!pvC) RB_BAR();
                }
#undef RB_ISSUE
#undef RB_WAIT6
            } else {
                const int it = wave, g = lane >> 4, c = lane & 15;
                bf16* Yb = (bf16*)(P_ws + (d ? WS_Y1 : WS_Y0));
                f32x4 ST[4];
#pragma unroll
                for (int jt = 0; jt < 4; ++jt) ST[jt] = (f32x4){0.f, 0.f, 0.f, 0.f};
                const f32x4 z4 = (f32x4){0.f, 0.f, 0.f, 0.f};
#define BX8(v) __builtin_bit_cast(pg8::bf16x8, v)
                RB_BAR();
                v4u nQ0, nQ1, nP0, nP1, nK0, nK1, nK2, nK3, nMA, nMB; f32x4 nG0, nG1, nG2, nG3; v2u nV;
#define RB_LDS(step_) do { const LAS unsigned char* sl_ = lds + ((step_) & (DEPTH - 1)) * SLOT; \
                    nQ0 = *(const LAS v4u*)(sl_ + lane * 16); nQ1 = *(const LAS v4u*)(sl_ + 1024 + lane * 16); nP0 = *(const LAS v4u*)(sl_ + 2048 + lane * 16); nP1 = *(const LAS v4u*)(sl_ + 3072 + lane * 16); \
                    nK0 = *(const LAS v4u*)(sl_ + 4096 + lane * 16); nK1 = *(const LAS v4u*)(sl_ + 5120 + lane * 16); nK2 = *(const LAS v4u*)(sl_ + 6144 + lane * 16); nK3 = *(const LAS v4u*)(sl_ + 7168 + lane * 16); \
                    nMA = *(const LAS v4u*)(sl_ + 8192 + lane * 16); nMB = *(const LAS v4u*)(sl_ + 9216 + lane * 16); \
                    nG0 = *(const LAS f32x4*)(sl_ + 10240 + 16 * g); nG1 = *(const LAS f32x4*)(sl_ + 10240 + 64 + 16 * g); nG2 = *(const LAS f32x4*)(sl_ + 10240 + 128 + 16 * g); nG3 = *(const LAS f32x4*)(sl_ + 10240 + 192 + 16 * g); \
                    nV = *(const LAS v2u*)(sl_ + 10496 + it * 512 + lane * 8); } while (0)
                RB_LDS(0);
                for (int step = 0; step < 144; ++step) {
                    const int sc = RB_SC(step);
                    if (pvA) { RB_BAR(); continue; }
                    const v4u Q0 = nQ0, Q1 = nQ1, P0 = nP0, P1 = nP1, K0 = nK0, K1 = nK1, K2 = nK2, K3 = nK3, MA = nMA, MB = nMB; const f32x4 G0 = nG0, G1 = nG1, G2 = nG2, G3 = nG3; const v2u Vd = nV;
                    if (step + 1 < 144) RB_LDS(step + 1);
                    const v4u bs0 = (v4u){pg8::cvt_pk_bf16(ST[0][0], ST[0][1]), pg8::cvt_pk_bf16(ST[0][2], ST[0][3]), pg8::cvt_pk_bf16(ST[1][0], ST[1][1]), pg8::cvt_pk_bf16(ST[1][2], ST[1][3])};
                    const v4u bs1 = (v4u){pg8::cvt_pk_bf16(ST[2][0], ST[2][1]), pg8::cvt_pk_bf16(ST[2][2], ST[2][3]), pg8::cvt_pk_bf16(ST[3][0], ST[3][1]), pg8::cvt_pk_bf16(ST[3][2], ST[3][3])};
                    f32x4 X = __builtin_amdgcn_mfma_f32_16x16x32_bf16(BX8(Q0), BX8(bs0), z4, 0, 0, 0);
                    X = __builtin_amdgcn_mfma_f32_16x16x32_bf16(BX8(Q1), BX8(bs1), X, 0, 0, 0);
                    X = __builtin_amdgcn_mfma_f32_16x16x32_bf16(BX8(((v4u){MA.x, MA.y, 0u, 0u})), BX8(((v4u){Vd.x, Vd.y, 0u, 0u})), X, 0, 0, 0);
                    const f32x4 U = __builtin_amdgcn_mfma_f32_16x16x32_bf16(BX8(((v4u){MA.z, MA.w, 0u, 0u})), BX8(((v4u){pg8::cvt_pk_bf16(X[0], X[1]), pg8::cvt_pk_bf16(X[2], X[3]), 0u, 0u})), z4, 0, 0, 0);
                    const v4u vu = (v4u){Vd.x, Vd.y, pg8::cvt_pk_bf16(U[0], U[1]), pg8::cvt_pk_bf16(U[2], U[3])};
                    if (sc >= 16) {
                        f32x4 Y = __builtin_amdgcn_mfma_f32_16x16x32_bf16(BX8(P0), BX8(bs0), z4, 0, 0, 0);
                        Y = __builtin_amdgcn_mfma_f32_16x16x32_bf16(BX8(P1), BX8(bs1), Y, 0, 0, 0);
                        Y = __builtin_amdgcn_mfma_f32_16x16x32_bf16(BX8(MB), BX8(vu), Y, 0, 0, 0);
                        bf16* yp = Yb + (size_t)(b * SEQ + (sc - 16) * 16 + 4 * g) * CW + h * 64 + 16 * it + c;
                        if (!pvB) { const unsigned y01 = pg8::cvt_pk_bf16(Y[0], Y[1]), y23 = pg8::cvt_pk_bf16(Y[2], Y[3]); yp[0] = (bf16)y01; yp[CW] = (bf16)(y01 >> 16); yp[2 * CW] = (bf16)y23; yp[3 * CW] = (bf16)(y23 >> 16); } else asm volatile("" :: "v"(Y[0]), "v"(Y[1]), "v"(Y[2]), "v"(Y[3]));
                    }
                    ST[0] = __builtin_amdgcn_mfma_f32_16x16x32_bf16(BX8(K0), BX8(vu), G0 * ST[0], 0, 0, 0);
                    ST[1] = __builtin_amdgcn_mfma_f32_16x16x32_bf16(BX8(K1), BX8(vu), G1 * ST[1], 0, 0, 0);
                    ST[2] = __builtin_amdgcn_mfma_f32_16x16x32_bf16(BX8(K2), BX8(vu), G2 * ST[2], 0, 0, 0);
                    ST[3] = __builtin_amdgcn_mfma_f32_16x16x32_bf16(BX8(K3), BX8(vu), G3 * ST[3], 0, 0, 0);
                    if (!pvC) RB_BAR();
                }
#undef RB_LDS
            }
#undef RB_SC
#undef RB_BAR
        } else {
        {
            const int xw = (bx - 2 * BATCH * NH) * NWAVES + wave, XNW = (G - 2 * BATCH * NH) * NWAVES;
            for (int it = 8 * 32 + xw; it < 24 * 32; it += XNW) {
                const int cb = it >> 5, kc = it & 31, k0 = kc * 32, n0 = cb * 256 + lane * 4;
                float sb[9];
#pragma unroll
                for (int b = 0; b < 9; ++b) { const float cv = (b < 8) ? args.in[1][b * D + k0 + (lane & 31)] : args.in[3][k0 + (lane & 31)]; sb[b] = cv / (1.f + __expf(-cv)); }
                f32x4 acc[9];
#pragma unroll
                for (int b = 0; b < 9; ++b) acc[b] = (f32x4){0.f, 0.f, 0.f, 0.f};
#pragma unroll
                for (int kk = 0; kk < 32; ++kk) {
                    const f32x4 wv = *(const f32x4*)(args.in[4] + (size_t)(k0 + kk) * MODW + n0);
#pragma unroll
                    for (int b = 0; b < 9; ++b) { const float s = __builtin_bit_cast(float, __builtin_amdgcn_readlane(__builtin_bit_cast(int, sb[b]), kk)); acc[b] += wv * s; }
                }
#pragma unroll
                for (int b = 0; b < 9; ++b) { float* p = P_modb + b * MODW + n0; atomicAdd(p, acc[b].x); atomicAdd(p + 1, acc[b].y); atomicAdd(p + 2, acc[b].z); atomicAdd(p + 3, acc[b].w); }
            }
            LAS float* scr0 = (LAS float*)(lds + wave * 16384);
            bf16* WoutT = (bf16*)(P_ws + WS_WOUT);
            for (int it = xw; it < (D / 64) * (D / 32); it += XNW) transpose_item(args.in[21], D, D, WoutT, 0, scr0, it, lane);
        }
        {
            const float* const P_w_up = TABP(22);
            const float* const P_w_down = TABP(25);
            LAS float* scr = (LAS float*)(lds + wave * 16384);
            bf16* WupT = (bf16*)(P_ws + WS_WUP); bf16* WdnT = (bf16*)(P_ws + WS_WDN);
            constexpr int I_UP = (D / 64) * (F2 / 32), I_DN = (DFF / 64) * (D / 32);
            (void)P_w_down; (void)WdnT; (void)I_DN;
            for (int it = (bx - 2 * BATCH * NH) * NWAVES + wave; it < I_UP; it += (G - 2 * BATCH * NH) * NWAVES) transpose_item(P_w_up, D, F2, WupT, 0, scr, it, lane);
        }
        {
        const float* const P_fourier_g = TABP(20);
        bf16* FN = (bf16*)(P_ws + WS_FN);
        const bf16* Yf = (const bf16*)(P_outb + OUT_YF); const float* ALT = (const float*)(P_ws + WS_ALT);
        for (int row = (bx - 2 * BATCH * NH) * NWAVES + wave; row < MLAT; row += (G - 2 * BATCH * NH) * NWAVES) {
            const int b = row >> 11, k = row & (SEQ - 1), kk = k <= 1024 ? k : 2048 - k;
            float v0, v1, v2, v3, v4, v5, v6, v7;
            if (k == 1024) { const float* ap = ALT + b * 512 + lane * 8; const float s_ = 0.00276213586400995f;
                v0 = ap[0] * s_; v1 = ap[1] * s_; v2 = ap[2] * s_; v3 = ap[3] * s_; v4 = ap[4] * s_; v5 = ap[5] * s_; v6 = ap[6] * s_; v7 = ap[7] * s_; }
            else {
                const bf16* yc = Yf + (size_t)kk * 4096 + b * 512 + lane * 8; const size_t PS = (size_t)2048 * 4096, SS = (size_t)1024 * 4096;
                const v4u c0 = *(const v4u*)yc, c1 = *(const v4u*)(yc + PS), s0 = *(const v4u*)(yc + SS), s1 = *(const v4u*)(yc + SS + PS);
                const float sg = (k == 0) ? 0.f : (k < 1024 ? -1.f : 1.f);
                v0 = (bflo(c0.x) + bflo(c1.x)) + sg * (bflo(s0.x) + bflo(s1.x)); v1 = (bfhi(c0.x) + bfhi(c1.x)) + sg * (bfhi(s0.x) + bfhi(s1.x));
                v2 = (bflo(c0.y) + bflo(c1.y)) + sg * (bflo(s0.y) + bflo(s1.y)); v3 = (bfhi(c0.y) + bfhi(c1.y)) + sg * (bfhi(s0.y) + bfhi(s1.y));
                v4 = (bflo(c0.z) + bflo(c1.z)) + sg * (bflo(s0.z) + bflo(s1.z)); v5 = (bfhi(c0.z) + bfhi(c1.z)) + sg * (bfhi(s0.z) + bfhi(s1.z));
                v6 = (bflo(c0.w) + bflo(c1.w)) + sg * (bflo(s0.w) + bflo(s1.w)); v7 = (bfhi(c0.w) + bfhi(c1.w)) + sg * (bfhi(s0.w) + bfhi(s1.w));
            }
            const float ss = wave_sum((v0 * v0 + v1 * v1) + (v2 * v2 + v3 * v3) + (v4 * v4 + v5 * v5) + (v6 * v6 + v7 * v7));
            const float rstd = 1.f / sqrtf(ss * (1.f / 512.f) + 1e-6f);
            const f32x4 g0 = *(const f32x4*)(P_fourier_g + lane * 8), g1 = *(const f32x4*)(P_fourier_g + lane * 8 + 4);
            v4u o; o.x = pk2(v0 * rstd * g0.x, v1 * rstd * g0.y); o.y = pk2(v2 * rstd * g0.z, v3 * rstd * g0.w);
            o.z = pk2(v4 * rstd * g1.x, v5 * rstd * g1.y); o.w = pk2(v6 * rstd * g1.z, v7 * rstd * g1.w);
            *(v4u*)(FN + (size_t)row * FW + lane * 8) = o;
        }
        }
        }
    }
    GRID_BAR();

    REPS(4)
    {
        PHASE_VARS
        const float* const P_gn_g = TABP(18);
        const float* const P_gn_b = TABP(19);
        const float* const P_fourier_g = TABP(20);
        const int g = lane >> 4, n = lane & 15, h = wave;
        const bf16* G2T = (const bf16*)(P_ws + WS_G2T); const bf16* SG = (const bf16*)(P_outb + OUT_SGD);
        const bf16* Y0 = (const bf16*)(P_ws + WS_Y0); const bf16* Y1 = (const bf16*)(P_ws + WS_Y1);
        const float* CF = (const float*)(P_outb + OUT_COEF);
        bf16* AR = (bf16*)(P_ws + WS_AR);
        pg8::bf16x8 gw_[4][4];
#pragma unroll
        for (int ks = 0; ks < 4; ++ks)
#pragma unroll
            for (int ct = 0; ct < 4; ++ct) gw_[ks][ct] = *(const pg8::bf16x8*)(G2T + (size_t)(h * 64 + 16 * ct + n) * 128 + 32 * ks + 8 * g);
        for (int ci0 = bx; ci0 < BATCH * 128; ci0 += 2 * G) {
            pg8::bf16x8 sg_[2][4]; v2u ya_[2][4], yb_[2][4]; float cf_[2]; unsigned vv_[2][16]; int rowS[2]; bool val_[2];
#pragma unroll
            for (int s_ = 0; s_ < 2; ++s_) {
                const int cix = ci0 + s_ * G; val_[s_] = cix < BATCH * 128; const int ci = val_[s_] ? cix : ci0;
                const int b = ci >> 7, lc = ci & 127, sc = lc + 16, row = b * SEQ + lc * 16 + n; rowS[s_] = row;
#pragma unroll
                for (int ks = 0; ks < 4; ++ks) sg_[s_][ks] = *(const pg8::bf16x8*)(SG + (size_t)row * 128 + 32 * ks + 8 * g);
#pragma unroll
                for (int ct = 0; ct < 4; ++ct) { const size_t o = (size_t)row * CW + h * 64 + 16 * ct + 4 * g; ya_[s_][ct] = *(const v2u*)(Y0 + o); yb_[s_][ct] = *(const v2u*)(Y1 + o); }
                cf_[s_] = CF[(size_t)row * 8 + h];
                const unsigned short* vd = (const unsigned short*)(P_ws + WS_VD + (((size_t)(b * 144 + sc)) * 8 + h) * 2048);
#pragma unroll
                for (int ct = 0; ct < 4; ++ct)
#pragma unroll
                    for (int e = 0; e < 4; ++e) vv_[s_][ct * 4 + e] = vd[ct * 256 + (16 * (n >> 2) + 4 * g + e) * 4 + (n & 3)];
            }
#pragma unroll
            for (int s_ = 0; s_ < 2; ++s_) {
                const int row = rowS[s_];
                f32x4 gt[4];
#pragma unroll
                for (int ct = 0; ct < 4; ++ct) gt[ct] = (f32x4){0.f, 0.f, 0.f, 0.f};
#pragma unroll
                for (int ks = 0; ks < 4; ++ks)
#pragma unroll
                    for (int ct = 0; ct < 4; ++ct) gt[ct] = __builtin_amdgcn_mfma_f32_16x16x32_bf16(gw_[ks][ct], sg_[s_][ks], gt[ct], 0, 0, 0);
                f32x4 y[4]; float s = 0.f;
#pragma unroll
                for (int ct = 0; ct < 4; ++ct) { const v2u a_ = ya_[s_][ct], b_ = yb_[s_][ct]; y[ct] = (f32x4){bflo(a_.x) + bflo(b_.x), bfhi(a_.x) + bfhi(b_.x), bflo(a_.y) + bflo(b_.y), bfhi(a_.y) + bfhi(b_.y)}; s += (y[ct].x + y[ct].y) + (y[ct].z + y[ct].w); }
                s += __shfl_xor(s, 16); s += __shfl_xor(s, 32);
                const float mu = s * (1.f / 64.f); float q = 0.f;
#pragma unroll
                for (int ct = 0; ct < 4; ++ct) { y[ct] = y[ct] - mu; q += (y[ct].x * y[ct].x + y[ct].y * y[ct].y) + (y[ct].z * y[ct].z + y[ct].w * y[ct].w); }
                q += __shfl_xor(q, 16); q += __shfl_xor(q, 32);
                const float rstd = 1.f / sqrtf(q * (1.f / 64.f) + 64e-5f), cf = cf_[s_];
#pragma unroll
                for (int ct = 0; ct < 4; ++ct) {
                    const int cb = h * 64 + 16 * ct + 4 * g; const f32x4 gg = *(const f32x4*)(P_gn_g + cb), gb = *(const f32x4*)(P_gn_b + cb);
                    float o[4];
#pragma unroll
                    for (int e = 0; e < 4; ++e) { const float vv = bf2f((unsigned short)vv_[s_][ct * 4 + e]);
                        o[e] = (y[ct][e] * rstd * gg[e] + gb[e] + cf * vv) * gt[ct][e]; }
                    if (val_[s_]) *(v2u*)(AR + (size_t)row * CW + cb) = (v2u){pk2(o[0], o[1]), pk2(o[2], o[3])};
                }
            }
        }
    }
    GRID_BAR();

    REPS(12)
    {
        PHASE_VARS
        const float* const P_x = TABP(0);
        const float* const P_ada_b = TABP(5);
        const float* const P_w_out = TABP(21);
        pg8::Gemm g{(const bf16*)(P_ws + WS_FN), (const bf16*)(P_ws + WS_WOUT), MLAT, D, D, FW, D, 8, (long)WS_AR - (long)WS_FN - 8 * 128};
        pg8::StaticOrder S; S.init(MLAT, D, G, bx);
        const float* const P_norm2_g = TABP(7);
        pg8::RowSumSq st{(unsigned*)(P_ws + WS_XBUF), ctl + CW_SEAM};
        pg8::EpiResNormMod E{P_x, P_outp, (bf16*)(P_ws + WS_H2), P_modb, P_ada_b, P_norm2_g, 2 * D, 3 * D, 4 * D, st};
        pg8::gemm_phase<pg8::EpiResNormMod, pg8::StaticOrder, false, true>(lds, g, S, E);
    }
    GRID_BAR();

    for (int half = 0; half < 2; ++half) {
        const float* const P_w_up = TABP(22);
        const float* const P_fconv_w = TABP(23);
        const float* const P_fconv_b = TABP(24);
        REPS(13)
        {
            PHASE_VARS
            pg8::Gemm g{(const bf16*)(P_ws + WS_H2) + (size_t)half * 8192 * D, (const bf16*)(P_ws + WS_WUP), 8192, F2, D, D, D, 0, 0}; pg8::StaticOrder S; S.init(8192, F2, G, bx);
            pg8::EpiBf16 E{(bf16*)(P_ws + WS_U2), F2, PROBE_DUP == 13 && PROBE_VAR == 1 && rep_ == 1};
            pg8::gemm_phase<pg8::EpiBf16, pg8::StaticOrder, true, true>(lds, g, S, E);
            if (half == 0 && rep_ == 0) {
                const float* const P_w_down = TABP(25);
                const int nwg_ = (8192 / pg8::BM) * (F2 / pg8::BM), most_ = (nwg_ + G - 1) / G, n_full = nwg_ - (most_ - 1) * G, n_idle = G - n_full;
                const int first_ = n_idle > 0 ? n_full : 0, cnt_ = n_idle > 0 ? n_idle : G;
                if (bx >= first_) {
                    LAS float* scr = (LAS float*)(lds + wave * 16384); bf16* WdnT = (bf16*)(P_ws + WS_WDN);
                    for (int it = (bx - first_) * NWAVES + wave; it < (DFF / 64) * (D / 32); it += cnt_ * NWAVES) transpose_item(P_w_down, DFF, D, WdnT, 0, scr, it, lane);
                }
            }
        }
        GRID_BAR();
        REPS(5)
        {
            PHASE_VARS
            const float* const P_fconv_w = TABP(23);
            const float* const P_fconv_b = TABP(24);
            const bf16* U2 = (const bf16*)(P_ws + WS_U2); bf16* ACT = (bf16*)(P_ws + WS_ACT) + (size_t)half * 8192 * DFF;
            const int xcd = bx & 7, widx = (bx >> 3) * NWAVES + wave, nwx = (G >> 3) * NWAVES;
            for (int j = widx; j < 704; j += nwx) {
                int ln = lane; asm volatile("" : "+v"(ln));
                const int jj = 704 * xcd + j, comb = jj >> 7, r1 = jj & 127, seg = r1 & 7, gp = r1 >> 3, bl = comb / 11, fg = comb - bl * 11;
                const int f = fg * 256 + ln * 4, gc0 = seg * 8, gr = gp * 2;
                f32x4 wg[9], wv[9];
#pragma unroll
                for (int k = 0; k < 9; ++k) { wg[k] = *(const f32x4*)(P_fconv_w + (size_t)k * F2 + f); wv[k] = *(const f32x4*)(P_fconv_w + (size_t)k * F2 + DFF + f); }
                const f32x4 bg = *(const f32x4*)(P_fconv_b + f), bv = *(const f32x4*)(P_fconv_b + DFF + f);
                const int ra = gr > 0 ? gr - 1 : gr, rd = gr + 2 < 32 ? gr + 2 : gr + 1; const unsigned mra = gr > 0 ? 0xffffffffu : 0u, mrd = gr + 2 < 32 ? 0xffffffffu : 0u;
                const bf16* ub = U2 + (size_t)(bl * SEQ) * F2 + f;
                v2u cg[3][4], cv[3][4];
#define P7_LOADCOL(slot, gc) do { const int gcc = (gc) < 0 ? 0 : ((gc) > 63 ? 63 : (gc)); const unsigned mc = ((gc) < 0 || (gc) > 63) ? 0u : 0xffffffffu; \
                    const bf16* pa = ub + (size_t)(ra * 64 + gcc) * F2; const bf16* pb = ub + (size_t)(gr * 64 + gcc) * F2; const bf16* pc = pb + (size_t)64 * F2; const bf16* pd = ub + (size_t)(rd * 64 + gcc) * F2; \
                    v2u a0 = *(const v2u*)pa, a1 = *(const v2u*)pb, a2 = *(const v2u*)pc, a3 = *(const v2u*)pd, d0 = *(const v2u*)(pa + DFF), d1 = *(const v2u*)(pb + DFF), d2 = *(const v2u*)(pc + DFF), d3 = *(const v2u*)(pd + DFF); \
                    const unsigned ma_ = mc & mra, md_ = mc & mrd; \
                    cg[slot][0] = (v2u){a0.x & ma_, a0.y & ma_}; cg[slot][1] = (v2u){a1.x & mc, a1.y & mc}; cg[slot][2] = (v2u){a2.x & mc, a2.y & mc}; cg[slot][3] = (v2u){a3.x & md_, a3.y & md_}; \
                    cv[slot][0] = (v2u){d0.x & ma_, d0.y & ma_}; cv[slot][1] = (v2u){d1.x & mc, d1.y & mc}; cv[slot][2] = (v2u){d2.x & mc, d2.y & mc}; cv[slot][3] = (v2u){d3.x & md_, d3.y & md_}; } while (0)
                P7_LOADCOL(0, gc0 - 1); P7_LOADCOL(1, gc0);
#pragma unroll
                for (int j = 0; j < 8; ++j) {
                    P7_LOADCOL((j + 2) % 3, gc0 + j + 1);
#pragma unroll
                    for (int orow = 0; orow < 2; ++orow) {
                        f32x4 ga = bg, va = bv;
#pragma unroll
                        for (int dc = 0; dc < 3; ++dc) { const int sl = (j + dc) % 3;
#pragma unroll
                            for (int dr = 0; dr < 3; ++dr) { const v2u xg = cg[sl][orow + dr], xv = cv[sl][orow + dr]; const int k = dr * 3 + dc;
                                ga += wg[k] * (f32x4){bflo(xg.x), bfhi(xg.x), bflo(xg.y), bfhi(xg.y)};
                                va += wv[k] * (f32x4){bflo(xv.x), bfhi(xv.x), bflo(xv.y), bfhi(xv.y)}; } }
                        float r[4];
#pragma unroll
                        for (int q = 0; q < 4; ++q) r[q] = ga[q] * sigm_fast(ga[q]) * va[q];
                        *(v2u*)(ACT + (size_t)(bl * SEQ + (gr + orow) * 64 + gc0 + j) * DFF + f) = (v2u){pg8::cvt_pk_bf16(r[0], r[1]), pg8::cvt_pk_bf16(r[2], r[3])};
                    }
                }
#undef P7_LOADCOL
            }
        }
        GRID_BAR();
    }

    {
        PHASE_VARS
        const float* const P_ada_b = TABP(5);
        const float* const P_w_down = TABP(25);
        pg8::Gemm g{(const bf16*)(P_ws + WS_ACT), (const bf16*)(P_ws + WS_WDN), MLAT, D, DFF, DFF, DFF, 0, 0}; pg8::StaticOrder S; S.init(MLAT, D, G, bx);
        const float* const P_final_g = TABP(26);
        pg8::RowSumSq st{(unsigned*)(P_ws + WS_XBUF + 262144), ctl + CW_SEAM + SEAM_BANK};
        pg8::EpiResNorm E{P_outp, P_outp, P_modb, P_ada_b, P_final_g, 5 * D, st};
        pg8::gemm_phase<pg8::EpiResNorm, pg8::StaticOrder, false, true>(lds, g, S, E);
    }

}

extern "C" void kernel_launch(void* const* d_in, const int* in_sizes, int n_in, void* d_out, int out_size, void* d_ws, size_t ws_size, hipStream_t stream) {
    static int grid = 0;
    if (grid == 0) {
        if (n_in != 27 || out_size != MLAT * D || ws_size < WS_END) { fprintf(stderr, "kernel_launch: unexpected sizes n_in %d out %d ws %zu\n", n_in, out_size, ws_size); grid = -1; return; }
        int dev = 0, cus = 0, per_cu = 0;
        if (hipGetDevice(&dev) != hipSuccess || hipDeviceGetAttribute(&cus, hipDeviceAttributeMultiprocessorCount, dev) != hipSuccess) { grid = -1; return; }
        if (hipFuncSetAttribute((const void*)fwd_kernel, hipFuncAttributeMaxDynamicSharedMemorySize, LDS_BYTES) != hipSuccess) { fprintf(stderr, "kernel_launch: hipFuncSetAttribute failed\n"); grid = -1; return; }
        if (hipOccupancyMaxActiveBlocksPerMultiprocessor(&per_cu, (const void*)fwd_kernel, NWAVES * 64, LDS_BYTES) != hipSuccess || per_cu < 1) { fprintf(stderr, "kernel_launch: occupancy query says %d\n", per_cu); }
        (void)hipGetLastError();
        grid = cus;
    }
    if (grid < 0) return;
    if (hipMemsetAsync((char*)d_ws + WS_CTL, 0, CTL_ZERO_BYTES, stream) != hipSuccess) { fprintf(stderr, "kernel_launch: memset failed\n"); return; }
    Args a{};
    for (int i = 0; i < 27; ++i) a.in[i] = (const float*)d_in[i];
    a.out = (float*)d_out; a.ws = (unsigned char*)d_ws;
    void* kargs[] = {&a};
    hipError_t e = hipLaunchCooperativeKernel((const void*)fwd_kernel, dim3(grid), dim3(NWAVES * 64), kargs, LDS_BYTES, stream);
    if (e != hipSuccess) fprintf(stderr, "kernel_launch: cooperative launch failed: %s (grid %d)\n", hipGetErrorString(e), grid);
}
```

Before: 831.0 us.

## Replace grid barriers with counter gates and overlap prologue, scan and epilogue loads

Several unrelated changes land together. Two grid-wide barriers, after the DFT GEMM and after the first FFN conv half, become per-block done counters with spin-waits in later consumers. The modulation GEMV moves to a dedicated group of blocks, and the DFT twiddle table is now computed with hardware sin/cos. The norm prologue loads rows before waiting on the modulation counter, the RWKV scan splits leftover work across directions, and the readout loop is software-pipelined. Nontemporal loads and an adaptive spin-sleep are also added. The aim is to cut barrier stalls and expose memory-level parallelism, at the cost of subtle ordering risks from relaxed-atomic gates without acquire fences.

Result: faster. 795.1 us (-4.3%).

```diff
diff --git a/kernel.hip b/kernel.hip
--- a/kernel.hip
+++ b/kernel.hip
@@ -53,9 +53,10 @@
 
 struct EpiBf16 {
     static constexpr bool PERM = true, AFTER_DRAIN = false;
-    bf16_t* O; int ldc; bool skip;
+    bf16_t* O; int ldc; bool skip; const unsigned* gate; unsigned need;
     __device__ __forceinline__ void operator()(const f32x4 (&acc)[2][2][4][2], const Unit& u, int wr, int wc, int fr, int fq) const {
         const int row0 = u.pm * BM + wr * 64 + fr; const int col0 = u.pn * BM + wc * 32 + 8 * fq;
+        if (need) { unsigned spins_ = 0; while (__hip_atomic_load(gate, __ATOMIC_RELAXED, __HIP_MEMORY_SCOPE_AGENT) < need) { __builtin_amdgcn_s_sleep(4); if (++spins_ > (1u << 22)) break; } }
         if (skip) { if (acc[0][0][0][0][0] == 12345.678f) O[0] = 1; return; }
 #pragma unroll
         for (int ai = 0; ai < 2; ++ai)
@@ -412,7 +413,7 @@
 constexpr int MODW = 6 * D;
 
 constexpr size_t MiB = 1u << 20;
-constexpr size_t WS_CTL = 0, CTL_ZERO_BYTES = 1 * MiB;
+constexpr size_t WS_CTL = 0, CTL_ZERO_BYTES = 512 * 1024;
 constexpr size_t WS_PTRS = 128 * 1024;
 constexpr size_t WS_ALT = 480 * 1024;
 constexpr size_t WS_MOD = 256 * 1024;
@@ -427,7 +428,7 @@
 constexpr size_t REC_BYTES = 10496, REC_BATCH = (size_t)144 * 8 * 2 * REC_BYTES;
 constexpr size_t WS_REC06 = 75 * MiB, OUT_REC7 = 32 * MiB;
 constexpr size_t WS_VD = 237 * MiB;
-constexpr size_t OUT_SGD = 56 * MiB, OUT_COEF = 60 * MiB;
+constexpr size_t OUT_SGD = 56 * MiB, OUT_COEF = 60 * MiB, OUT_COEF2 = 61 * MiB;
 static_assert(WS_REC06 + 7 * REC_BATCH <= WS_VD && OUT_REC7 + REC_BATCH <= OUT_SGD && WS_VD + 18 * MiB <= 256 * MiB, "record regions");
 constexpr size_t WS_W2T = 512 * 1024, WS_A2T = WS_W2T + 131072, WS_G2T = WS_A2T + 131072;
 constexpr size_t WS_Y0 = 3 * MiB, WS_Y1 = 19 * MiB;
@@ -442,6 +443,7 @@
 constexpr size_t WS_END = 256 * MiB;
 constexpr int CW_BAR = 4096;
 constexpr int CW_MODCNT = 3840;
+constexpr int CW_F2DONE = 8192, CW_P7DONE = 8256;
 constexpr int CW_SEAM = 16384, SEAM_BANK = 4096;
 
 constexpr int RING_BYTES = 131072;
@@ -477,7 +479,7 @@
 __device__ __forceinline__ unsigned xb_ld(unsigned* p)              { return __hip_atomic_load(p, __ATOMIC_RELAXED, __HIP_MEMORY_SCOPE_AGENT); }
 __device__ __forceinline__ unsigned xb_add(unsigned* p, unsigned v) { return __hip_atomic_fetch_add(p, v, __ATOMIC_RELAXED, __HIP_MEMORY_SCOPE_AGENT); }
 __device__ __forceinline__ unsigned xb_xcc_id() { return (unsigned)__builtin_amdgcn_s_getreg((3 << 11) | 20) & 0xFu; }
-#define XB_SPIN(cond, bar) do { unsigned _sp = 0; while (cond) { __builtin_amdgcn_s_sleep(1); \
+#define XB_SPIN(cond, bar) do { unsigned _sp = 0; while (cond) { if (_sp < 32u) __builtin_amdgcn_s_sleep(1); else if (_sp < 128u) __builtin_amdgcn_s_sleep(4); else __builtin_amdgcn_s_sleep(16);     \
     if ((++_sp & 255u) == 0u) { if (xb_ld(&(bar)[XB_TMO])) break; if (_sp > XB_SPIN_CAP) { atomicAdd(&(bar)[XB_TMO], 1u); break; } } } } while (0)
 struct XcdBarrier { unsigned* bar; unsigned x; volatile LAS unsigned* st; };
 __device__ __forceinline__ XcdBarrier xcd_barrier_post(unsigned* bar, volatile LAS unsigned* st) {
@@ -531,7 +533,7 @@
     const int nblk = N / 32, kb = item / nblk, nb = item % nblk, k0 = 64 * kb, n0 = 32 * nb;
     f32x4 v[8];
 #pragma unroll
-    for (int i = 0; i < 8; ++i) v[i] = *(const f32x4*)(W + (size_t)(k0 + (lane >> 3) + 8 * i) * N + n0 + 4 * (lane & 7));
+    for (int i = 0; i < 8; ++i) v[i] = __builtin_nontemporal_load((const f32x4*)(W + (size_t)(k0 + (lane >> 3) + 8 * i) * N + n0 + 4 * (lane & 7)));
 #pragma unroll
     for (int i = 0; i < 8; ++i) { LAS float* d = scr + ((lane >> 3) + 8 * i) * 33 + 4 * (lane & 7); d[0] = v[i].x; d[1] = v[i].y; d[2] = v[i].z; d[3] = v[i].w; }
     LDS_WAIT(); asm volatile("" ::: "memory");
@@ -559,6 +561,24 @@
 }
 
 
+__device__ __forceinline__ void norm_mod_load(const float* xrow, f32x4 (&v)[4], int lane) {
+#pragma unroll
+    for (int j = 0; j < 4; ++j) v[j] = __builtin_nontemporal_load((const f32x4*)(xrow + 4 * lane + 256 * j));
+}
+__device__ __forceinline__ void norm_mod_finish(const f32x4 (&v)[4], const float* g, const float* modrow, const float* adab, int shoff, int scoff, bf16* orow, int lane) {
+    float s = 0.f;
+#pragma unroll
+    for (int j = 0; j < 4; ++j) s += (v[j].x * v[j].x + v[j].y * v[j].y) + (v[j].z * v[j].z + v[j].w * v[j].w);
+    const float rstd = 1.f / sqrtf(wave_sum(s) * (1.f / D) + 1e-6f);
+#pragma unroll
+    for (int j = 0; j < 4; ++j) { const int c = 4 * lane + 256 * j;
+        const f32x4 gg = *(const f32x4*)(g + c);
+        const f32x4 sc = *(const f32x4*)(modrow + scoff + c) + *(const f32x4*)(adab + scoff + c);
+        const f32x4 sh = *(const f32x4*)(modrow + shoff + c) + *(const f32x4*)(adab + shoff + c);
+        const f32x4 y = (v[j] * rstd * gg) * (sc + 1.f) + sh;
+        v2u o; o.x = pk2(y.x, y.y); o.y = pk2(y.z, y.w);
+        *(v2u*)(orow + c) = o; }
+}
 __device__ __forceinline__ float sigm_fast(float x) { return __builtin_amdgcn_rcpf(1.f + __builtin_amdgcn_exp2f(-1.442695041f * x)); }
 __device__ __forceinline__ float tanh_fast(float x) { return 1.f - 2.f * __builtin_amdgcn_rcpf(1.f + __builtin_amdgcn_exp2f(2.885390082f * x)); }
 template <int K> __device__ __forceinline__ float dpp_shr(float x) { return __builtin_bit_cast(float, __builtin_amdgcn_update_dpp(0, __builtin_bit_cast(int, x), 0x110 | K, 0xf, 0xf, true)); }
@@ -610,53 +630,93 @@
     {
         PHASE_VARS
         unsigned* modcnt = ctl + CW_MODCNT;
-        MOD_GEMV(0, 8 * 32)
-        asm volatile("s_waitcnt vmcnt(0)" ::: "memory");
-        __syncthreads();
-        if (tid == 0 && bx * NWAVES < 256) { __builtin_amdgcn_fence(__ATOMIC_RELEASE, "agent"); asm volatile("s_waitcnt vmcnt(0)" ::: "memory"); const int mine = (bx * NWAVES < 256) ? ((256 - bx * NWAVES) < NWAVES ? (256 - bx * NWAVES) : NWAVES) : 0;
-            __hip_atomic_fetch_add(modcnt, (unsigned)mine, __ATOMIC_RELAXED, __HIP_MEMORY_SCOPE_AGENT); }
-        LAS float* scr = (LAS float*)(lds + wave * 16384);
-        bf16* WinT = (bf16*)(P_ws + WS_WIN);
-        constexpr int I_IN = (D / 64) * (PROJ / 32);
-        for (int it = gw; it < I_IN; it += NGW) transpose_item(args.in[8], D, PROJ, WinT, 0, scr, it, lane);
-        for (int i = gt; i < (PROJP - PROJ) * D / 8; i += NGT) *(v4u*)(WinT + (size_t)PROJ * D + (size_t)i * 8) = (v4u){0u, 0u, 0u, 0u};
-        {
-            bf16* W2T = (bf16*)(P_ws + WS_W2T); bf16* A2T = (bf16*)(P_ws + WS_A2T); bf16* G2T = (bf16*)(P_ws + WS_G2T);
-            for (int i = gt; i < 2 * CW * 64; i += NGT) { const int d = i >> 15, c = (i >> 6) & 511, rr = i & 63;
-                W2T[i] = (bf16)f2bf(args.in[11][(size_t)(d * 64 + rr) * CW + c]); A2T[i] = (bf16)f2bf(args.in[13][(size_t)(d * 64 + rr) * CW + c]); }
-            for (int i = gt; i < CW * 128; i += NGT) { const int c = i >> 7, q = i & 127; G2T[i] = (bf16)f2bf(args.in[14][(size_t)q * CW + c]); }
+        const bool fastg = (G >= 64 * 2);
+        if (fastg && bx < 64) {
+            const int cb = bx >> 3, k0 = (bx & 7) * 128 + wave * 16, n0 = cb * 256 + lane * 4;
+            float sb[9];
+#pragma unroll
+            for (int b = 0; b < 9; ++b) { const float cv = (b < 8) ? args.in[1][b * D + k0 + (lane & 15)] : args.in[3][k0 + (lane & 15)]; sb[b] = cv / (1.f + __expf(-cv)); }
+            f32x4 acc[9];
+#pragma unroll
+            for (int b = 0; b < 9; ++b) acc[b] = (f32x4){0.f, 0.f, 0.f, 0.f};
+#pragma unroll
+            for (int kk = 0; kk < 16; ++kk) {
+                const f32x4 wv = *(const f32x4*)(args.in[4] + (size_t)(k0 + kk) * MODW + n0);
+#pragma unroll
+                for (int b = 0; b < 9; ++b) { const float s_ = __builtin_bit_cast(float, __builtin_amdgcn_readlane(__builtin_bit_cast(int, sb[b]), kk)); acc[b] += wv * s_; }
+            }
+            LAS float* red = (LAS float*)lds;
+#pragma unroll
+            for (int b = 0; b < 9; ++b) *(LAS f32x4*)(red + (wave * 9 + b) * 256 + lane * 4) = acc[b];
+            __syncthreads();
+            for (int q = tid; q < 9 * 64; q += NWAVES * 64) { const int b = q >> 6, c4 = (q & 63) * 4;
+                f32x4 t = *(const LAS f32x4*)(red + b * 256 + c4);
+#pragma unroll
+                for (int w = 1; w < 8; ++w) t += *(const LAS f32x4*)(red + (w * 9 + b) * 256 + c4);
+                float* p_ = P_modb + b * MODW + cb * 256 + c4; atomicAdd(p_, t.x); atomicAdd(p_ + 1, t.y); atomicAdd(p_ + 2, t.z); atomicAdd(p_ + 3, t.w); }
+            asm volatile("s_waitcnt vmcnt(0)" ::: "memory");
+            __syncthreads();
+            if (tid == 0) { __builtin_amdgcn_fence(__ATOMIC_RELEASE, "agent"); asm volatile("s_waitcnt vmcnt(0)" ::: "memory"); __hip_atomic_fetch_add(modcnt, 4u, __ATOMIC_RELAXED, __HIP_MEMORY_SCOPE_AGENT); }
+        } else if (!fastg) {
+            MOD_GEMV(0, 8 * 32)
+            asm volatile("s_waitcnt vmcnt(0)" ::: "memory");
+            __syncthreads();
+            if (tid == 0 && bx * NWAVES < 256) { __builtin_amdgcn_fence(__ATOMIC_RELEASE, "agent"); asm volatile("s_waitcnt vmcnt(0)" ::: "memory"); const int mine = (256 - bx * NWAVES) < NWAVES ? (256 - bx * NWAVES) : NWAVES;
+                __hip_atomic_fetch_add(modcnt, (unsigned)mine, __ATOMIC_RELAXED, __HIP_MEMORY_SCOPE_AGENT); }
+        }
+        if (!fastg || bx >= 64) {
+            const int ob = fastg ? bx - 64 : bx, on = fastg ? G - 64 : G;
+            const int ogw = ob * NWAVES + wave, ONGW = on * NWAVES, ogt = ob * (NWAVES * 64) + tid, ONGT = on * (NWAVES * 64);
+            LAS float* scr = (LAS float*)(lds + wave * 16384);
+            bf16* WinT = (bf16*)(P_ws + WS_WIN);
+            constexpr int I_IN = (D / 64) * (PROJ / 32);
+            for (int it = ogw; it < I_IN; it += ONGW) transpose_item(args.in[8], D, PROJ, WinT, 0, scr, it, lane);
+            for (int i = ogt; i < (PROJP - PROJ) * D / 8; i += ONGT) *(v4u*)(WinT + (size_t)PROJ * D + (size_t)i * 8) = (v4u){0u, 0u, 0u, 0u};
+            {
+                bf16* W2T = (bf16*)(P_ws + WS_W2T); bf16* A2T = (bf16*)(P_ws + WS_A2T); bf16* G2T = (bf16*)(P_ws + WS_G2T);
+                for (int i = ogt; i < 2 * CW * 64; i += ONGT) { const int d = i >> 15, c = (i >> 6) & 511, rr = i & 63;
+                    W2T[i] = (bf16)f2bf(args.in[11][(size_t)(d * 64 + rr) * CW + c]); A2T[i] = (bf16)f2bf(args.in[13][(size_t)(d * 64 + rr) * CW + c]); }
+                for (int i = ogt; i < CW * 128; i += ONGT) { const int c = i >> 7, q = i & 127; G2T[i] = (bf16)f2bf(args.in[14][(size_t)q * CW + c]); }
+            }
+            {
+                bf16* Adft = (bf16*)(P_ws + WS_ADFT);
+                const float sc = 0.00276213586400995f;
+                for (int i = ogt; i < 2048 * 256; i += ONGT) {
+                    const int r = i >> 8, ch = i & 255, t0 = ch * 8, k = r & 1023; const bool isS = r >= 1024;
+                    float v[8];
+#pragma unroll
+                    for (int j = 0; j < 8; ++j) { const float rev = (float)((k * (t0 + j)) & 2047) * (1.f / 2048.f); v[j] = (isS ? __builtin_amdgcn_sinf(rev) : __builtin_amdgcn_cosf(rev)) * sc; }
+                    v4u o; o.x = pk2(v[0], v[1]); o.y = pk2(v[2], v[3]); o.z = pk2(v[4], v[5]); o.w = pk2(v[6], v[7]);
+                    *(v4u*)(Adft + (size_t)r * 2048 + (size_t)ch * 8) = o;
+                }
+            }
         }
         if (bx == 0 && tid < 27) ((const float**)(P_ws + WS_PTRS))[tid] = args.in[tid];
-        __syncthreads();
-        LAS float* tab = (LAS float*)lds;
-        for (int m = tid; m < 2048; m += NWAVES * 64) { float sn, cs; sincospif((float)m * (1.f / 1024.f), &sn, &cs); tab[2 * m] = cs; tab[2 * m + 1] = sn; }
-        __syncthreads();
-        bf16* Adft = (bf16*)(P_ws + WS_ADFT);
-        const float sc = 0.00276213586400995f;
-        for (int i = gt; i < 2048 * 256; i += NGT) {
-            const int r = i >> 8, ch = i & 255, t0 = ch * 8, k = r & 1023; const bool isS = r >= 1024;
-            float v[8];
-#pragma unroll
-            for (int j = 0; j < 8; ++j) { const int m = (k * (t0 + j)) & 2047; v[j] = (isS ? tab[2 * m + 1] : tab[2 * m]) * sc; }
-            v4u o; o.x = pk2(v[0], v[1]); o.y = pk2(v[2], v[3]); o.z = pk2(v[4], v[5]); o.w = pk2(v[6], v[7]);
-            *(v4u*)(Adft + (size_t)r * 2048 + (size_t)ch * 8) = o;
-        }
-        if (tid == 0) { unsigned spins = 0;
-            while (__hip_atomic_load(modcnt, __ATOMIC_RELAXED, __HIP_MEMORY_SCOPE_AGENT) < 256u) { __builtin_amdgcn_s_sleep(2); if (++spins > (1u << 22)) break; }
-            __builtin_amdgcn_fence(__ATOMIC_ACQUIRE, "agent");
-            asm volatile("s_waitcnt vmcnt(0)" ::: "memory"); }
-        __syncthreads();
         {
             const float* const P_x = args.in[0];
             const float* const P_ctx = args.in[2];
             const float* const P_ada_b = args.in[5];
             const float* const P_norm1_g = args.in[6];
             bf16* Hb = (bf16*)(P_ws + WS_H);
-            for (int row = gw; row < MTOT; row += NGW) {
-                const float* xr = row < MLAT ? P_x + (size_t)row * D : P_ctx + (size_t)(row - MLAT) * D;
-                const int mb = row < MLAT ? (row >> 11) : 8;
-                norm_mod_row(xr, P_norm1_g, P_modb + (size_t)mb * MODW, P_ada_b, 0, D, Hb + (size_t)row * D, lane);
-            }
+#define P1_LOAD3(xv_, row0_) do { _Pragma("unroll") for (int j = 0; j < 3; ++j) { const int rw = (row0_) + j * NGW, row = rw < MTOT ? rw : (row0_); \
+                norm_mod_load(row < MLAT ? P_x + (size_t)row * D : P_ctx + (size_t)(row - MLAT) * D, xv_[j], lane); } } while (0)
+#define P1_FIN3(xv_, row0_) do { _Pragma("unroll") for (int j = 0; j < 3; ++j) { const int row = (row0_) + j * NGW; if (row < MTOT) { const int mb = row < MLAT ? (row >> 11) : 8; \
+                norm_mod_finish(xv_[j], P_norm1_g, P_modb + (size_t)mb * MODW, P_ada_b, 0, D, Hb + (size_t)row * D, lane); } } } while (0)
+            f32x4 xa[3][4], xb[3][4], xc[3][4];
+            const int rA = gw, rB = gw + 3 * NGW, rC = gw + 6 * NGW;
+            if (rA < MTOT) P1_LOAD3(xa, rA);
+            if (rB < MTOT) P1_LOAD3(xb, rB);
+            if (rC < MTOT) P1_LOAD3(xc, rC);
+            if (tid == 0) { unsigned spins = 0;
+                while (__hip_atomic_load(modcnt, __ATOMIC_RELAXED, __HIP_MEMORY_SCOPE_AGENT) < 256u) { __builtin_amdgcn_s_sleep(2); if (++spins > (1u << 22)) break; }
+                __builtin_amdgcn_fence(__ATOMIC_ACQUIRE, "agent"); asm volatile("s_waitcnt vmcnt(0)" ::: "memory"); }
+            __syncthreads();
+            if (rA < MTOT) P1_FIN3(xa, rA);
+            if (rB < MTOT) P1_FIN3(xb, rB);
+            if (rC < MTOT) P1_FIN3(xc, rC);
+            for (int row0 = gw + 9 * NGW; row0 < MTOT; row0 += 3 * NGW) { P1_LOAD3(xa, row0); P1_FIN3(xa, row0); }
+#undef P1_LOAD3
+#undef P1_FIN3
         }
     }
     GRID_BAR();
@@ -727,8 +787,9 @@
         pg8::Gemm g{(const bf16*)(P_ws + WS_ADFT), (const bf16*)(P_ws + WS_PQT), 2048, 4096, 1024, 2048, 4096, 0, 0}; pg8::DftOrder S{G, bx};
         pg8::EpiYpart E{(bf16*)(P_outb + OUT_YF)};
         pg8::gemm_phase<pg8::EpiYpart, pg8::DftOrder, true, true>(lds, g, S, E);
-    }
-    GRID_BAR();
+        asm volatile("s_waitcnt vmcnt(0)" ::: "memory"); __syncthreads();
+        if (tid == 0 && rep_ == 0) __hip_atomic_fetch_add(ctl + CW_F2DONE, 1u, __ATOMIC_RELAXED, __HIP_MEMORY_SCOPE_AGENT);
+    }
 
     REPS(2)
     {
@@ -762,7 +823,13 @@
                 PRL[i] = v; }
         }
         __syncthreads();
-        for (int bi = hb * NWAVES + wave; bi < BATCH * 144; bi += nhb * NWAVES) {
+        const int ra_wi = hb * NWAVES + wave, ra_W = nhb * NWAVES, ra_RF = (BATCH * 144) / ra_W, ra_LEFT = BATCH * 144 - ra_RF * ra_W; const bool ra_split = 2 * ra_LEFT <= ra_W;
+        bool ra_gate_ok = false;
+        for (int rk = 0; rk <= ra_RF; ++rk) {
+            int bi, dlo, dhi;
+            if (rk < ra_RF) { bi = ra_wi + ra_W * rk; dlo = 0; dhi = 2; }
+            else if (ra_split) { if (ra_wi >= 2 * ra_LEFT) break; bi = ra_RF * ra_W + (ra_wi >> 1); dlo = ra_wi & 1; dhi = dlo + 1; }
+            else { if (ra_wi >= ra_LEFT) break; bi = ra_RF * ra_W + ra_wi; dlo = 0; dhi = 2; }
             int ln = lane; asm volatile("" : "+v"(ln)); ln &= 63;
             const int g = ln >> 4, n = ln & 15, rowD0 = 4 * g;
             const int b = bi / 144, sc = bi - b * 144;
@@ -835,14 +902,14 @@
                 for (int e = 0; e < 4; e += 2) { const unsigned vp_ = pg8::cvt_pk_bf16(Vv[ct][e], Vv[ct][e + 1]); tl[2 * TT + (16 * ct + 4 * g + e) * TS + n] = (unsigned short)vp_; tl[2 * TT + (16 * ct + 4 * g + e + 1) * TS + n] = (unsigned short)(vp_ >> 16); }
             LDS_WAIT(); asm volatile("" ::: "memory");
             {
-                unsigned char* vd = P_ws + WS_VD + ((size_t)bi * 8 + h) * 2048;
-#pragma unroll
-                for (int it = 0; it < 4; ++it) { const v2u w = *(const LAS v2u*)(tl + 2 * TT + (16 * it + n) * TS + 4 * g); if (!nost) __builtin_nontemporal_store(w, (v2u*)(vd + it * 512 + ln * 8)); }
+                unsigned char* vd = P_ws + WS_VD + ((size_t)(b * 8 + h) * 144 + sc) * 2048;
+#pragma unroll
+                for (int it = 0; it < 4; ++it) { const v2u w = *(const LAS v2u*)(tl + 2 * TT + (16 * it + n) * TS + 4 * g); if (!nost && dlo == 0) __builtin_nontemporal_store(w, (v2u*)(vd + it * 512 + ln * 8)); }
             }
             float cpart = 0.f;
 #pragma unroll 1
-            for (int d = 0; d < 2; ++d) {
-                unsigned char* rec = recbase(P_ws, P_outb, b) + ((size_t)(sc * 8 + h) * 2 + d) * REC_BYTES;
+            for (int d = dlo; d < dhi; ++d) {
+                unsigned char* rec = recbase(P_ws, P_outb, b) + ((size_t)(h * 2 + d) * 144 + sc) * REC_BYTES;
                 f32x4 aw[4], aa[4];
 #pragma unroll
                 for (int ct = 0; ct < 4; ++ct) {
@@ -876,6 +943,9 @@
                     }
                     Qf[m] = pack8(Qv[0], Qv[1]); Pf[m] = pack8(Pv[0], Pv[1]); Ktf[m] = pack8(Ktv[0], Ktv[1]); Btf[m] = pack8(Btv[0], Btv[1]);
                 }
+                if (!ra_gate_ok) {
+                    unsigned spins_ = 0; while (__hip_atomic_load(ctl + CW_F2DONE, __ATOMIC_RELAXED, __HIP_MEMORY_SCOPE_AGENT) < (unsigned)G) { __builtin_amdgcn_s_sleep(4); if (++spins_ > (1u << 22)) break; }
+                    ra_gate_ok = true; }
                 if (!nost) { __builtin_nontemporal_store(Qf[0], (pg8::bf16x8*)(rec + ln * 16)); __builtin_nontemporal_store(Qf[1], (pg8::bf16x8*)(rec + 1024 + ln * 16));
                 __builtin_nontemporal_store(Pf[0], (pg8::bf16x8*)(rec + 2048 + ln * 16)); __builtin_nontemporal_store(Pf[1], (pg8::bf16x8*)(rec + 3072 + ln * 16)); }
                 const f32x4 z4 = (f32x4){0.f, 0.f, 0.f, 0.f};
@@ -914,8 +984,8 @@
                 const int g2_ = ln2 >> 4, row2 = rowbase + t0 + (ln2 & 15);
                 const bf16* ur2 = Ur + (size_t)row2 * 2048;
                 cpart += __shfl_xor(cpart, 16); cpart += __shfl_xor(cpart, 32);
-                if (g2_ == 0 && !nost) ((float*)(P_outb + OUT_COEF))[(size_t)row2 * 8 + h] = cpart;
-                if (!nost) {
+                if (g2_ == 0 && !nost) ((float*)(P_outb + (dlo == 0 ? OUT_COEF : OUT_COEF2)))[(size_t)row2 * 8 + h] = cpart;
+                if (!nost && dlo == 0) {
                     const v2u sgw = *(const v2u*)(ur2 + 1792 + 16 * h + 4 * g2_);
                     bf16* sg = (bf16*)(P_outb + OUT_SGD) + (size_t)row2 * 128 + 16 * h + 4 * g2_;
                     *(v2u*)sg = (v2u){pg8::cvt_pk_bf16(sigm_fast(bflo(sgw.x)), sigm_fast(bfhi(sgw.x))), pg8::cvt_pk_bf16(sigm_fast(bflo(sgw.y)), sigm_fast(bfhi(sgw.y)))};
@@ -930,22 +1000,22 @@
         PHASE_VARS
         const bool pvA = (PROBE_DUP == 3 && PROBE_VAR == 2 && rep_ == 1), pvB = (PROBE_DUP == 3 && (PROBE_VAR == 3 || PROBE_VAR == 4) && rep_ == 1), pvC = (PROBE_DUP == 3 && PROBE_VAR == 4 && rep_ == 1);
         if (bx < 2 * BATCH * NH) {
-            constexpr int SLOT = 12544, DEPTH = 8;
+            constexpr int SLOT = 12544, DEPTH = 10;
             const int d = bx >> 6, b = (bx >> 3) & 7, h = bx & 7;
-            const unsigned char* rbase = recbase(P_ws, P_outb, b) + ((size_t)h * 2 + d) * REC_BYTES;
-            const unsigned char* vbase = P_ws + WS_VD + (((size_t)b * 144) * 8 + h) * 2048;
+            const unsigned char* rbase = recbase(P_ws, P_outb, b) + ((size_t)(h * 2 + d) * 144) * REC_BYTES;
+            const unsigned char* vbase = P_ws + WS_VD + ((size_t)(b * 8 + h) * 144) * 2048;
 #define RB_SC(step_) (d == 0 ? (step_) : ((step_) < 16 ? 15 - (step_) : 159 - (step_)))
 #define RB_BAR() do { asm volatile("" ::: "memory"); __builtin_amdgcn_s_barrier(); asm volatile("" ::: "memory"); } while (0)
             if (wave >= 4) {
                 const int w = wave - 4;
-#define RB_ISSUE(step_) do { const int sc_ = RB_SC(step_); LAS unsigned char* sl_ = lds + ((step_) & (DEPTH - 1)) * SLOT; \
-                    const unsigned char* rec_ = rbase + (size_t)sc_ * (16 * REC_BYTES); const unsigned char* vd_ = vbase + (size_t)sc_ * (8 * 2048); \
+#define RB_ISSUE(step_) do { const int sc_ = RB_SC(step_); LAS unsigned char* sl_ = lds + ((step_) % DEPTH) * SLOT; \
+                    const unsigned char* rec_ = rbase + (size_t)sc_ * REC_BYTES; const unsigned char* vd_ = vbase + (size_t)sc_ * 2048; \
                     _Pragma("unroll") for (int q_ = 0; q_ < 3; ++q_) { const int id_ = w + 4 * q_; \
                         const unsigned char* src_ = (id_ < 10) ? rec_ + id_ * 1024 : vd_ + (id_ - 10) * 1024; \
                         LAS unsigned char* dst_ = sl_ + ((id_ < 10) ? id_ * 1024 : 10496 + (id_ - 10) * 1024); \
                         __builtin_amdgcn_global_load_lds((const unsigned*)(src_ + lane * 16), (LAS unsigned*)dst_, 16, 0, 0); } \
                     if (w == 0) __builtin_amdgcn_global_load_lds((const unsigned*)(rec_ + 10240 + lane * 4), (LAS unsigned*)(sl_ + 10240), 4, 0, 0); } while (0)
-#define RB_WAIT6() do { if (w == 0) asm volatile("s_waitcnt vmcnt(20)" ::: "memory"); else asm volatile("s_waitcnt vmcnt(15)" ::: "memory"); } while (0)
+#define RB_WAIT6() do { if (w == 0) asm volatile("s_waitcnt vmcnt(28)" ::: "memory"); else asm volatile("s_waitcnt vmcnt(21)" ::: "memory"); } while (0)
                 if (!pvB) { for (int s = 0; s < DEPTH - 1; ++s) RB_ISSUE(s);
                 RB_WAIT6(); }
                 RB_BAR();
@@ -966,13 +1036,14 @@
 #define BX8(v) __builtin_bit_cast(pg8::bf16x8, v)
                 RB_BAR();
                 v4u nQ0, nQ1, nP0, nP1, nK0, nK1, nK2, nK3, nMA, nMB; f32x4 nG0, nG1, nG2, nG3; v2u nV;
-#define RB_LDS(step_) do { const LAS unsigned char* sl_ = lds + ((step_) & (DEPTH - 1)) * SLOT; \
+#define RB_LDS(step_) do { const LAS unsigned char* sl_ = lds + ((step_) % DEPTH) * SLOT; \
                     nQ0 = *(const LAS v4u*)(sl_ + lane * 16); nQ1 = *(const LAS v4u*)(sl_ + 1024 + lane * 16); nP0 = *(const LAS v4u*)(sl_ + 2048 + lane * 16); nP1 = *(const LAS v4u*)(sl_ + 3072 + lane * 16); \
                     nK0 = *(const LAS v4u*)(sl_ + 4096 + lane * 16); nK1 = *(const LAS v4u*)(sl_ + 5120 + lane * 16); nK2 = *(const LAS v4u*)(sl_ + 6144 + lane * 16); nK3 = *(const LAS v4u*)(sl_ + 7168 + lane * 16); \
                     nMA = *(const LAS v4u*)(sl_ + 8192 + lane * 16); nMB = *(const LAS v4u*)(sl_ + 9216 + lane * 16); \
                     nG0 = *(const LAS f32x4*)(sl_ + 10240 + 16 * g); nG1 = *(const LAS f32x4*)(sl_ + 10240 + 64 + 16 * g); nG2 = *(const LAS f32x4*)(sl_ + 10240 + 128 + 16 * g); nG3 = *(const LAS f32x4*)(sl_ + 10240 + 192 + 16 * g); \
                     nV = *(const LAS v2u*)(sl_ + 10496 + it * 512 + lane * 8); } while (0)
                 RB_LDS(0);
+                __builtin_amdgcn_s_setprio(3);
                 for (int step = 0; step < 144; ++step) {
                     const int sc = RB_SC(step);
                     if (pvA) { RB_BAR(); continue; }
@@ -998,6 +1069,7 @@
                     ST[3] = __builtin_amdgcn_mfma_f32_16x16x32_bf16(BX8(K3), BX8(vu), G3 * ST[3], 0, 0, 0);
                     if (!pvC) RB_BAR();
                 }
+                __builtin_amdgcn_s_setprio(0);
 #undef RB_LDS
             }
 #undef RB_SC
@@ -1005,6 +1077,34 @@
         } else {
         {
             const int xw = (bx - 2 * BATCH * NH) * NWAVES + wave, XNW = (G - 2 * BATCH * NH) * NWAVES;
+            const int sw_ = bx - 2 * BATCH * NH, nsw_ = G - 2 * BATCH * NH;
+            if (nsw_ >= 64) {
+                if (sw_ < 64) {
+                    const int it = 8 * 32 + sw_ * NWAVES + wave, cb = it >> 5, kc = it & 31, k0 = kc * 32, n0 = cb * 256 + lane * 4;
+                    float sb[9];
+#pragma unroll
+                    for (int b = 0; b < 9; ++b) { const float cv = (b < 8) ? args.in[1][b * D + k0 + (lane & 31)] : args.in[3][k0 + (lane & 31)]; sb[b] = cv / (1.f + __expf(-cv)); }
+                    f32x4 acc[9];
+#pragma unroll
+                    for (int b = 0; b < 9; ++b) acc[b] = (f32x4){0.f, 0.f, 0.f, 0.f};
+#pragma unroll
+                    for (int kk = 0; kk < 32; ++kk) {
+                        const f32x4 wv = *(const f32x4*)(args.in[4] + (size_t)(k0 + kk) * MODW + n0);
+#pragma unroll
+                        for (int b = 0; b < 9; ++b) { const float s_ = __builtin_bit_cast(float, __builtin_amdgcn_readlane(__builtin_bit_cast(int, sb[b]), kk)); acc[b] += wv * s_; }
+                    }
+                    LAS float* red = (LAS float*)lds;
+#pragma unroll
+                    for (int b = 0; b < 9; ++b) *(LAS f32x4*)(red + (wave * 9 + b) * 256 + lane * 4) = acc[b];
+                    __syncthreads();
+                    for (int q = tid; q < 9 * 64; q += NWAVES * 64) { const int b = q >> 6, c4 = (q & 63) * 4;
+                        f32x4 t = *(const LAS f32x4*)(red + b * 256 + c4);
+#pragma unroll
+                        for (int w = 1; w < 8; ++w) t += *(const LAS f32x4*)(red + (w * 9 + b) * 256 + c4);
+                        float* p_ = P_modb + b * MODW + cb * 256 + c4; atomicAdd(p_, t.x); atomicAdd(p_ + 1, t.y); atomicAdd(p_ + 2, t.z); atomicAdd(p_ + 3, t.w); }
+                    __syncthreads();
+                }
+            } else
             for (int it = 8 * 32 + xw; it < 24 * 32; it += XNW) {
                 const int cb = it >> 5, kc = it & 31, k0 = kc * 32, n0 = cb * 256 + lane * 4;
                 float sb[9];
@@ -1046,7 +1146,7 @@
                 v0 = ap[0] * s_; v1 = ap[1] * s_; v2 = ap[2] * s_; v3 = ap[3] * s_; v4 = ap[4] * s_; v5 = ap[5] * s_; v6 = ap[6] * s_; v7 = ap[7] * s_; }
             else {
                 const bf16* yc = Yf + (size_t)kk * 4096 + b * 512 + lane * 8; const size_t PS = (size_t)2048 * 4096, SS = (size_t)1024 * 4096;
-                const v4u c0 = *(const v4u*)yc, c1 = *(const v4u*)(yc + PS), s0 = *(const v4u*)(yc + SS), s1 = *(const v4u*)(yc + SS + PS);
+                const v4u c0 = __builtin_nontemporal_load((const v4u*)yc), c1 = __builtin_nontemporal_load((const v4u*)(yc + PS)), s0 = __builtin_nontemporal_load((const v4u*)(yc + SS)), s1 = __builtin_nontemporal_load((const v4u*)(yc + SS + PS));
                 const float sg = (k == 0) ? 0.f : (k < 1024 ? -1.f : 1.f);
                 v0 = (bflo(c0.x) + bflo(c1.x)) + sg * (bflo(s0.x) + bflo(s1.x)); v1 = (bfhi(c0.x) + bfhi(c1.x)) + sg * (bfhi(s0.x) + bfhi(s1.x));
                 v2 = (bflo(c0.y) + bflo(c1.y)) + sg * (bflo(s0.y) + bflo(s1.y)); v3 = (bfhi(c0.y) + bfhi(c1.y)) + sg * (bfhi(s0.y) + bfhi(s1.y));
@@ -1081,54 +1181,41 @@
         for (int ks = 0; ks < 4; ++ks)
 #pragma unroll
             for (int ct = 0; ct < 4; ++ct) gw_[ks][ct] = *(const pg8::bf16x8*)(G2T + (size_t)(h * 64 + 16 * ct + n) * 128 + 32 * ks + 8 * g);
+        pg8::bf16x8 sg_[2][4]; v2u ya_[2][4], yb_[2][4]; float cf_[2]; unsigned vv_[2][16]; int rowS[2]; bool val_[2];
+#define R3_MAP(v_) ((G == 256) ? ((bx & 7) * 128 + (bx >> 3) + 32 * ((v_) >> 8)) : (v_))
+#define R3_LOAD(s_, cix_, ALWAYS) do { const int cix = (cix_); val_[s_] = cix < BATCH * 128; const int ci = R3_MAP(val_[s_] ? cix : bx); if (ALWAYS || val_[s_]) { \
+            const int b = ci >> 7, lc = ci & 127, sc = lc + 16, row = b * SEQ + lc * 16 + n; rowS[s_] = row; \
+            _Pragma("unroll") for (int ks = 0; ks < 4; ++ks) sg_[s_][ks] = *(const pg8::bf16x8*)(SG + (size_t)row * 128 + 32 * ks + 8 * g); \
+            _Pragma("unroll") for (int ct = 0; ct < 4; ++ct) { const size_t o = (size_t)row * CW + h * 64 + 16 * ct + 4 * g; ya_[s_][ct] = *(const v2u*)(Y0 + o); yb_[s_][ct] = *(const v2u*)(Y1 + o); } \
+            cf_[s_] = CF[(size_t)row * 8 + h]; \
+            { const int ra_W = (G >> 3) * NWAVES, ra_RF = (BATCH * 144) / ra_W, ra_LEFT = BATCH * 144 - ra_RF * ra_W; if (2 * ra_LEFT <= ra_W && b * 144 + sc >= ra_RF * ra_W) cf_[s_] += ((const float*)(P_outb + OUT_COEF2))[(size_t)row * 8 + h]; } \
+            const unsigned short* vd = (const unsigned short*)(P_ws + WS_VD + ((size_t)(b * 8 + h) * 144 + sc) * 2048); \
+            _Pragma("unroll") for (int ct = 0; ct < 4; ++ct) _Pragma("unroll") for (int e = 0; e < 4; ++e) vv_[s_][ct * 4 + e] = vd[ct * 256 + (16 * (n >> 2) + 4 * g + e) * 4 + (n & 3)]; } } while (0)
+#define R3_COMPUTE(s_) do { const int row = rowS[s_]; \
+            f32x4 gt[4]; \
+            _Pragma("unroll") for (int ct = 0; ct < 4; ++ct) gt[ct] = (f32x4){0.f, 0.f, 0.f, 0.f}; \
+            _Pragma("unroll") for (int ks = 0; ks < 4; ++ks) _Pragma("unroll") for (int ct = 0; ct < 4; ++ct) gt[ct] = __builtin_amdgcn_mfma_f32_16x16x32_bf16(gw_[ks][ct], sg_[s_][ks], gt[ct], 0, 0, 0); \
+            f32x4 y[4]; float s = 0.f; \
+            _Pragma("unroll") for (int ct = 0; ct < 4; ++ct) { const v2u a_ = ya_[s_][ct], b_ = yb_[s_][ct]; y[ct] = (f32x4){bflo(a_.x) + bflo(b_.x), bfhi(a_.x) + bfhi(b_.x), bflo(a_.y) + bflo(b_.y), bfhi(a_.y) + bfhi(b_.y)}; s += (y[ct].x + y[ct].y) + (y[ct].z + y[ct].w); } \
+            s += __shfl_xor(s, 16); s += __shfl_xor(s, 32); \
+            const float mu = s * (1.f / 64.f); float q = 0.f; \
+            _Pragma("unroll") for (int ct = 0; ct < 4; ++ct) { y[ct] = y[ct] - mu; q += (y[ct].x * y[ct].x + y[ct].y * y[ct].y) + (y[ct].z * y[ct].z + y[ct].w * y[ct].w); } \
+            q += __shfl_xor(q, 16); q += __shfl_xor(q, 32); \
+            const float rstd = 1.f / sqrtf(q * (1.f / 64.f) + 64e-5f), cf = cf_[s_]; \
+            _Pragma("unroll") for (int ct = 0; ct < 4; ++ct) { \
+                const int cb = h * 64 + 16 * ct + 4 * g; const f32x4 gg = *(const f32x4*)(P_gn_g + cb), gb = *(const f32x4*)(P_gn_b + cb); \
+                float o[4]; \
+                _Pragma("unroll") for (int e = 0; e < 4; ++e) { const float vv = bf2f((unsigned short)vv_[s_][ct * 4 + e]); o[e] = (y[ct][e] * rstd * gg[e] + gb[e] + cf * vv) * gt[ct][e]; } \
+                if (val_[s_]) *(v2u*)(AR + (size_t)row * CW + cb) = (v2u){pk2(o[0], o[1]), pk2(o[2], o[3])}; } } while (0)
+        R3_LOAD(0, bx, true); R3_LOAD(1, bx + G, true);
         for (int ci0 = bx; ci0 < BATCH * 128; ci0 += 2 * G) {
-            pg8::bf16x8 sg_[2][4]; v2u ya_[2][4], yb_[2][4]; float cf_[2]; unsigned vv_[2][16]; int rowS[2]; bool val_[2];
-#pragma unroll
-            for (int s_ = 0; s_ < 2; ++s_) {
-                const int cix = ci0 + s_ * G; val_[s_] = cix < BATCH * 128; const int ci = val_[s_] ? cix : ci0;
-                const int b = ci >> 7, lc = ci & 127, sc = lc + 16, row = b * SEQ + lc * 16 + n; rowS[s_] = row;
-#pragma unroll
-                for (int ks = 0; ks < 4; ++ks) sg_[s_][ks] = *(const pg8::bf16x8*)(SG + (size_t)row * 128 + 32 * ks + 8 * g);
-#pragma unroll
-                for (int ct = 0; ct < 4; ++ct) { const size_t o = (size_t)row * CW + h * 64 + 16 * ct + 4 * g; ya_[s_][ct] = *(const v2u*)(Y0 + o); yb_[s_][ct] = *(const v2u*)(Y1 + o); }
-                cf_[s_] = CF[(size_t)row * 8 + h];
-                const unsigned short* vd = (const unsigned short*)(P_ws + WS_VD + (((size_t)(b * 144 + sc)) * 8 + h) * 2048);
-#pragma unroll
-                for (int ct = 0; ct < 4; ++ct)
-#pragma unroll
-                    for (int e = 0; e < 4; ++e) vv_[s_][ct * 4 + e] = vd[ct * 256 + (16 * (n >> 2) + 4 * g + e) * 4 + (n & 3)];
-            }
-#pragma unroll
-            for (int s_ = 0; s_ < 2; ++s_) {
-                const int row = rowS[s_];
-                f32x4 gt[4];
-#pragma unroll
-                for (int ct = 0; ct < 4; ++ct) gt[ct] = (f32x4){0.f, 0.f, 0.f, 0.f};
-#pragma unroll
-                for (int ks = 0; ks < 4; ++ks)
-#pragma unroll
-                    for (int ct = 0; ct < 4; ++ct) gt[ct] = __builtin_amdgcn_mfma_f32_16x16x32_bf16(gw_[ks][ct], sg_[s_][ks], gt[ct], 0, 0, 0);
-                f32x4 y[4]; float s = 0.f;
-#pragma unroll
-                for (int ct = 0; ct < 4; ++ct) { const v2u a_ = ya_[s_][ct], b_ = yb_[s_][ct]; y[ct] = (f32x4){bflo(a_.x) + bflo(b_.x), bfhi(a_.x) + bfhi(b_.x), bflo(a_.y) + bflo(b_.y), bfhi(a_.y) + bfhi(b_.y)}; s += (y[ct].x + y[ct].y) + (y[ct].z + y[ct].w); }
-                s += __shfl_xor(s, 16); s += __shfl_xor(s, 32);
-                const float mu = s * (1.f / 64.f); float q = 0.f;
-#pragma unroll
-                for (int ct = 0; ct < 4; ++ct) { y[ct] = y[ct] - mu; q += (y[ct].x * y[ct].x + y[ct].y * y[ct].y) + (y[ct].z * y[ct].z + y[ct].w * y[ct].w); }
-                q += __shfl_xor(q, 16); q += __shfl_xor(q, 32);
-                const float rstd = 1.f / sqrtf(q * (1.f / 64.f) + 64e-5f), cf = cf_[s_];
-#pragma unroll
-                for (int ct = 0; ct < 4; ++ct) {
-                    const int cb = h * 64 + 16 * ct + 4 * g; const f32x4 gg = *(const f32x4*)(P_gn_g + cb), gb = *(const f32x4*)(P_gn_b + cb);
-                    float o[4];
-#pragma unroll
-                    for (int e = 0; e < 4; ++e) { const float vv = bf2f((unsigned short)vv_[s_][ct * 4 + e]);
-                        o[e] = (y[ct][e] * rstd * gg[e] + gb[e] + cf * vv) * gt[ct][e]; }
-                    if (val_[s_]) *(v2u*)(AR + (size_t)row * CW + cb) = (v2u){pk2(o[0], o[1]), pk2(o[2], o[3])};
-                }
-            }
-        }
-    }
+            R3_COMPUTE(0); asm volatile("" ::: "memory"); R3_LOAD(0, ci0 + 2 * G, false);
+            R3_COMPUTE(1); asm volatile("" ::: "memory"); R3_LOAD(1, ci0 + 3 * G, false);
+        }
+    }
+#undef R3_LOAD
+#undef R3_MAP
+#undef R3_COMPUTE
     GRID_BAR();
 
     REPS(12)
@@ -1154,7 +1241,7 @@
         {
             PHASE_VARS
             pg8::Gemm g{(const bf16*)(P_ws + WS_H2) + (size_t)half * 8192 * D, (const bf16*)(P_ws + WS_WUP), 8192, F2, D, D, D, 0, 0}; pg8::StaticOrder S; S.init(8192, F2, G, bx);
-            pg8::EpiBf16 E{(bf16*)(P_ws + WS_U2), F2, PROBE_DUP == 13 && PROBE_VAR == 1 && rep_ == 1};
+            pg8::EpiBf16 E{(bf16*)(P_ws + WS_U2), F2, PROBE_DUP == 13 && PROBE_VAR == 1 && rep_ == 1, ctl + CW_P7DONE, half == 1 ? (unsigned)G : 0u};
             pg8::gemm_phase<pg8::EpiBf16, pg8::StaticOrder, true, true>(lds, g, S, E);
             if (half == 0 && rep_ == 0) {
                 const float* const P_w_down = TABP(25);
@@ -1212,8 +1299,12 @@
                 }
 #undef P7_LOADCOL
             }
-        }
-        GRID_BAR();
+            if (half == 0 && rep_ == 0) {
+                asm volatile("s_waitcnt vmcnt(0)" ::: "memory"); __syncthreads();
+                if (tid == 0) __hip_atomic_fetch_add(ctl + CW_P7DONE, 1u, __ATOMIC_RELAXED, __HIP_MEMORY_SCOPE_AGENT);
+            }
+        }
+        if (half == 1) GRID_BAR();
     }
 
     {
```
